# Optimization experiments

Hardware: AMD Instinct MI355X
Metric: run time of the kernel (lower is better)

## Reference

```python
"""Two-layer interleaved hybrid bidirectional encoder block.

Layer i uses token mixer (i mod 2): even layers use LongNet-style dilated sliding-window
attention (three dilation head groups merged by softmax-denominator weights, T5 relative
bias shared by all such layers). Odd layers use NATTEN-style 2-D neighbourhood attention
on a (ROWS x 64) token grid with a learned 2-D relative-position bias. Each layer is
pre-RMSNorm -> one combined input projection (q/k/v for every head group + SiLU gate path)
-> mixer (with per-head QK RMS-norm) -> output * silu(gate) -> one output projection
-> residual add. There is no separate channel mixer.

Inputs:  x (BATCH, SEQ, D_MODEL) float32 plus stacked per-layer parameters.
Output:  (BATCH, SEQ, D_MODEL).
"""
import math
import jax, jax.numpy as jnp
from jax import lax
import numpy as np

D_MODEL = 1024
BATCH = 8
SEQ = 4096
DEPTH = 2

HEAD_DIM = 64
N_HEADS = D_MODEL // HEAD_DIM
BRANCH_WIDTH = N_HEADS * HEAD_DIM
N_MIXERS = 2
DILATED_PAIRS = ((128, 1), (512, 4), (2048, 16))
N_DIL_GROUPS = len(DILATED_PAIRS)
T5_BUCKETS = 32
T5_MAX_DISTANCE = 1024
GRID_W = 64
NA_ROWS = 8
NA_COLS = 16
NA_COL_BLOCK = 16
NA_SLAB = NA_COL_BLOCK + NA_COLS
RMS_EPS = 1e-6
NEG_INF = -1e30
N_A_LAYERS = (DEPTH + N_MIXERS - 1) // N_MIXERS
N_B_LAYERS = DEPTH // N_MIXERS
A_IN_COLS = N_DIL_GROUPS * 3 * BRANCH_WIDTH + BRANCH_WIDTH
B_IN_COLS = 4 * BRANCH_WIDTH


def rms_norm(x, g):
    xf = x.astype(jnp.float32)
    y = xf * lax.rsqrt(jnp.mean(xf * xf, axis=-1, keepdims=True) + RMS_EPS)
    return (y * g.astype(jnp.float32)).astype(x.dtype)


def t5_bucket(rel):
    """Bidirectional T5 bucket of relative position rel = key - query (int32)."""
    half = T5_BUCKETS // 2
    max_exact = half // 2
    ret = jnp.where(rel > 0, half, 0)
    n = jnp.abs(rel)
    nf = jnp.maximum(n, 1).astype(jnp.float32)
    large = max_exact + (jnp.log(nf / max_exact) / math.log(T5_MAX_DISTANCE / max_exact)
                         * (half - max_exact)).astype(jnp.int32)
    large = jnp.minimum(large, half - 1)
    return ret + jnp.where(n < max_exact, n, large)


def _to_sub(t, dilation):
    b, s, h, dh = t.shape
    return t.reshape(b, s // dilation, dilation, h, dh).transpose(0, 2, 3, 1, 4)


def dilated_group_attention(q, k, v, bias_table, dilation, reach):
    """Centred dilated window: keys at offsets 0, +-d, ..., +-reach*d (strided gather by
    residue class), banded query blocks of length `reach` on each residue subsequence.
    q, k, v: (B, S, H, dh); bias_table: (H, T5_BUCKETS).
    Returns normalised output (B, S, H, dh) f32 and log-denominator (B, S, H) f32."""
    b, s, h, dh = q.shape
    length = s // dilation
    nb = -(-length // reach)
    lp = nb * reach
    qs = jnp.pad(_to_sub(q, dilation), ((0, 0), (0, 0), (0, 0), (0, lp - length), (0, 0)))
    kv_pad = ((0, 0), (0, 0), (0, 0), (reach, lp - length + reach), (0, 0))
    ks = jnp.pad(_to_sub(k, dilation), kv_pad)
    vs = jnp.pad(_to_sub(v, dilation), kv_pad)
    rel = np.arange(3 * reach)[None, :] - reach - np.arange(reach)[:, None]
    near = jnp.asarray(np.abs(rel) <= reach)
    bias = bias_table[:, t5_bucket(jnp.asarray(rel * dilation, dtype=jnp.int32))].astype(jnp.float32)
    scale = dh ** -0.5

    def block(i):
        start = i * reach
        qb = lax.dynamic_slice_in_dim(qs, start, reach, axis=3)
        kb = lax.dynamic_slice_in_dim(ks, start, 3 * reach, axis=3)
        vb = lax.dynamic_slice_in_dim(vs, start, 3 * reach, axis=3)
        key_pos = start - reach + jnp.arange(3 * reach)
        valid = near & ((key_pos >= 0) & (key_pos < length))[None, :]
        logits = jnp.einsum('brhqd,brhkd->brhqk', qb, kb).astype(jnp.float32) * scale + bias
        logits = jnp.where(valid, logits, NEG_INF)
        mx = jnp.max(logits, axis=-1, keepdims=True)
        p = jnp.exp(logits - mx)
        denom = jnp.sum(p, axis=-1)
        out = jnp.einsum('brhqk,brhkd->brhqd', p.astype(vb.dtype), vb).astype(jnp.float32) / denom[..., None]
        return out, mx[..., 0] + jnp.log(denom)

    out, lse = lax.map(block, jnp.arange(nb))
    out = out.transpose(1, 2, 3, 0, 4, 5).reshape(b, dilation, h, lp, dh)[:, :, :, :length]
    out = out.transpose(0, 3, 1, 2, 4).reshape(b, s, h, dh)
    lse = lse.transpose(1, 2, 3, 0, 4).reshape(b, dilation, h, lp)[:, :, :, :length]
    lse = lse.transpose(0, 3, 1, 2).reshape(b, s, h)
    return out, lse


def mixer_a(hn, w_in, w_out, q_gain, k_gain, t5_bias):
    """Dilated sliding-window attention, 3 dilation groups merged by denominators."""
    b, s, _ = hn.shape
    proj = hn @ w_in
    n_qkv = N_DIL_GROUPS * 3 * BRANCH_WIDTH
    qkv = proj[..., :n_qkv].reshape(b, s, N_DIL_GROUPS, 3, N_HEADS, HEAD_DIM)
    gate = proj[..., n_qkv:]
    outs, lses = [], []
    for g, (window, dilation) in enumerate(DILATED_PAIRS):
        q = rms_norm(qkv[:, :, g, 0], q_gain[g])
        k = rms_norm(qkv[:, :, g, 1], k_gain[g])
        v = qkv[:, :, g, 2]
        reach = (window // 2) // dilation
        o, lse = dilated_group_attention(q, k, v, t5_bias[g * N_HEADS:(g + 1) * N_HEADS],
                                         dilation, reach)
        outs.append(o)
        lses.append(lse)
    alpha = jax.nn.softmax(jnp.stack(lses), axis=0)
    y = jnp.sum(alpha[..., None] * jnp.stack(outs), axis=0)
    y = y.reshape(b, s, BRANCH_WIDTH).astype(hn.dtype) * jax.nn.silu(gate)
    return y @ w_out


def mixer_b(hn, w_in, w_out, q_gain, k_gain, rpb):
    """2-D neighbourhood attention over the (ROWS x GRID_W) grid with 2-D relative bias."""
    b, s, _ = hn.shape
    rows = s // GRID_W
    wr = min(NA_ROWS, rows)
    proj = hn @ w_in
    q, k, v, gate = jnp.split(proj, 4, axis=-1)
    q = rms_norm(q.reshape(b, s, N_HEADS, HEAD_DIM), q_gain) * (HEAD_DIM ** -0.5)
    k = rms_norm(k.reshape(b, s, N_HEADS, HEAD_DIM), k_gain)
    v = v.reshape(b, s, N_HEADS, HEAD_DIM)

    def to_grid(t):
        return t.reshape(b, rows, GRID_W, N_HEADS, HEAD_DIM).transpose(0, 3, 1, 2, 4)

    qg, kg, vg = to_grid(q), to_grid(k), to_grid(v)
    n_cb = GRID_W // NA_COL_BLOCK
    qcol = np.arange(GRID_W).reshape(n_cb, NA_COL_BLOCK)
    cstart = np.clip(qcol - NA_COLS // 2, 0, GRID_W - NA_COLS)
    slab0 = np.clip(np.arange(n_cb) * NA_COL_BLOCK - NA_COLS // 2, 0, GRID_W - NA_SLAB)
    slab_cols = slab0[:, None] + np.arange(NA_SLAB)
    kc = slab_cols[:, None, :]
    col_valid = jnp.asarray((kc >= cstart[..., None]) & (kc < cstart[..., None] + NA_COLS))
    col_idx = np.clip(kc - qcol[..., None], -(NA_COLS - 1), NA_COLS - 1) + NA_COLS - 1
    col_bias = rpb[:, :, col_idx].astype(jnp.float32)
    slab_cols_j = jnp.asarray(slab_cols)

    def row(r):
        rs = jnp.clip(r - wr // 2, 0, rows - wr)
        qr = lax.dynamic_index_in_dim(qg, r, axis=2, keepdims=False)
        qr = qr.reshape(b, N_HEADS, n_cb, NA_COL_BLOCK, HEAD_DIM)
        kr = lax.dynamic_slice_in_dim(kg, rs, wr, axis=2)[:, :, :, slab_cols_j, :]
        vr = lax.dynamic_slice_in_dim(vg, rs, wr, axis=2)[:, :, :, slab_cols_j, :]
        row_idx = rs + jnp.arange(wr) - r + NA_ROWS - 1
        bias = col_bias[:, row_idx].transpose(0, 2, 3, 1, 4)
        logits = jnp.einsum('bhcqd,bhrcjd->bhcqrj', qr, kr).astype(jnp.float32) + bias
        logits = jnp.where(col_valid[:, :, None, :], logits, NEG_INF)
        p = jax.nn.softmax(logits.reshape(b, N_HEADS, n_cb, NA_COL_BLOCK, wr * NA_SLAB), axis=-1)
        p = p.reshape(b, N_HEADS, n_cb, NA_COL_BLOCK, wr, NA_SLAB).astype(vr.dtype)
        out = jnp.einsum('bhcqrj,bhrcjd->bhcqd', p, vr)
        return out.reshape(b, N_HEADS, GRID_W, HEAD_DIM)

    out = lax.map(row, jnp.arange(rows))
    y = out.transpose(1, 0, 3, 2, 4).reshape(b, s, BRANCH_WIDTH).astype(hn.dtype)
    y = y * jax.nn.silu(gate)
    return y @ w_out


def setup_inputs(seed: int = 0) -> dict:
    key = jax.random.key(seed)
    ks = jax.random.split(key, 13)
    f32 = jnp.float32
    x = jax.random.normal(ks[0], (BATCH, SEQ, D_MODEL), f32)
    norm_gain = 1.0 + 0.02 * jax.random.normal(ks[1], (DEPTH, D_MODEL), f32)
    a_w_in = jax.random.normal(ks[2], (N_A_LAYERS, D_MODEL, A_IN_COLS), f32) * D_MODEL ** -0.5
    a_w_out = jax.random.normal(ks[3], (N_A_LAYERS, BRANCH_WIDTH, D_MODEL), f32) * BRANCH_WIDTH ** -0.5
    a_q_gain = 1.0 + 0.02 * jax.random.normal(ks[4], (N_A_LAYERS, N_DIL_GROUPS, HEAD_DIM), f32)
    a_k_gain = 1.0 + 0.02 * jax.random.normal(ks[5], (N_A_LAYERS, N_DIL_GROUPS, HEAD_DIM), f32)
    t5_bias = 0.1 * jax.random.normal(ks[6], (N_DIL_GROUPS * N_HEADS, T5_BUCKETS), f32)
    b_w_in = jax.random.normal(ks[7], (N_B_LAYERS, D_MODEL, B_IN_COLS), f32) * D_MODEL ** -0.5
    b_w_out = jax.random.normal(ks[8], (N_B_LAYERS, BRANCH_WIDTH, D_MODEL), f32) * BRANCH_WIDTH ** -0.5
    b_q_gain = 1.0 + 0.02 * jax.random.normal(ks[9], (N_B_LAYERS, HEAD_DIM), f32)
    b_k_gain = 1.0 + 0.02 * jax.random.normal(ks[10], (N_B_LAYERS, HEAD_DIM), f32)
    b_rpb = 0.1 * jax.random.normal(ks[11], (N_B_LAYERS, N_HEADS, 2 * NA_ROWS - 1, 2 * NA_COLS - 1), f32)
    return {"x": x, "norm_gain": norm_gain, "a_w_in": a_w_in, "a_w_out": a_w_out,
            "a_q_gain": a_q_gain, "a_k_gain": a_k_gain, "t5_bias": t5_bias,
            "b_w_in": b_w_in, "b_w_out": b_w_out, "b_q_gain": b_q_gain,
            "b_k_gain": b_k_gain, "b_rpb": b_rpb}


def reference(x, norm_gain, a_w_in, a_w_out, a_q_gain, a_k_gain, t5_bias,
              b_w_in, b_w_out, b_q_gain, b_k_gain, b_rpb):
    for i in range(DEPTH):
        hn = rms_norm(x, norm_gain[i])
        j = i // N_MIXERS
        if i % N_MIXERS == 0:
            y = mixer_a(hn, a_w_in[j], a_w_out[j], a_q_gain[j], a_k_gain[j], t5_bias)
        else:
            y = mixer_b(hn, b_w_in[j], b_w_out[j], b_q_gain[j], b_k_gain[j], b_rpb[j])
        x = x + y.astype(x.dtype)
    return x
```

## Files before the change

kernel.hip:

```cpp
#include <hip/hip_runtime.h>
#include <cstdio>
#include <cstdint>
namespace pg8 {
#define PG8_LAS __attribute__((address_space(3)))
typedef unsigned short bf16_t;
typedef short bf16x8 __attribute__((ext_vector_type(8)));
typedef float f32x4 __attribute__((ext_vector_type(4)));
typedef unsigned u32x4 __attribute__((ext_vector_type(4)));
typedef unsigned u32x2 __attribute__((ext_vector_type(2)));
constexpr int BM = 256, BK = 64, HALF = 128, HTB = HALF * BK * 2  , STAGE_BYTES = 8 * HTB, NXCD = 8, WGM = 8;

__host__ __device__ __forceinline__ int lds_byte(int r, int c) { const int st = (r >> 4) * 2 + (c >> 5), rr = r & 15, cc = c & 31, ob = rr * 64 + cc * 2; return st * 1024 + (ob ^ (((ob >> 9) & 1) << 5)); }
__host__ __device__ __forceinline__ void stage_rc(int b, int& R, int& C) { const int st = b / 1024, sb = b % 1024, swz = sb ^ (((sb >> 9) & 1) << 5); R = (st >> 1) * 16 + swz / 64; C = (st & 1) * 32 + (swz % 64) / 2; }
__host__ __device__ __forceinline__ int perm32(int rho) { const int n = rho >> 4, i = rho & 15; return 8 * (i >> 2) + 4 * n + (i & 3); }

struct Unit { int pm, pn; };
struct Gemm { const bf16_t* A; const bf16_t* Bt; int M, N, K; };

struct StaticOrder {
    int nM, nN, nwg, G, c;
    __host__ __device__ void init(int M, int N, int G_, int c_) { nM = M / BM; nN = N / BM; nwg = nM * nN; G = G_; c = c_; }
    __host__ __device__ bool next(int i, Unit& u) const {
        const long L = (long)i * G + c; if (L >= nwg) return false;
        int wgid = (int)L; { const int q = nwg / NXCD, r = nwg % NXCD, xcd = wgid % NXCD, off = wgid / NXCD; wgid = (xcd < r ? xcd * (q + 1) : r * (q + 1) + (xcd - r) * q) + off; }
        const int nig = WGM * nN, gid = wgid / nig, fm = gid * WGM, gsz = (nM - fm) < WGM ? (nM - fm) : WGM;
        u.pm = fm + ((wgid % nig) % gsz); u.pn = (wgid % nig) / gsz; return true;
    }
};

__device__ __forceinline__ unsigned cvt_pk_bf16(float lo, float hi) { unsigned r; asm volatile("v_cvt_pk_bf16_f32 %0, %1, %2" : "=v"(r) : "v"(lo), "v"(hi)); return r; }


constexpr float RMS_EPS = 1e-6f;
template <int MODE> struct EpiIn {
    static constexpr bool HEADMAP = true;
    bf16_t* qkv; size_t sec_stride; bf16_t* gate; const float* rs; const float* qg; const float* kg; int row_base; float qscale;
    __device__ __forceinline__ void operator()(const f32x4 (&acc)[2][2][4][2], const Unit& u, int wr, int wc, int fr, int fq) const {
        const int sec = u.pn >> 2, hq = u.pn & 3, h = hq * 4 + wc;
        int type, g = 0;
        if (MODE == 0) { if (sec == 9) type = 3; else { g = sec / 3; type = sec - 3 * g; } } else type = sec;
        const int shift = (MODE == 0) ? 2 * g : 0;
        f32x4 gv[2][2];
#pragma unroll
        for (int bj = 0; bj < 2; ++bj)
#pragma unroll
            for (int n = 0; n < 2; ++n) gv[bj][n] = (f32x4){1.f, 1.f, 1.f, 1.f};
        if (type < 2) {
            const float* gp = (type == 0 ? qg : kg) + (MODE == 0 ? g * 64 : 0) + 8 * fq;
            const float sc = (type == 0) ? qscale : 1.f;
#pragma unroll
            for (int bj = 0; bj < 2; ++bj)
#pragma unroll
                for (int n = 0; n < 2; ++n) gv[bj][n] = *(const f32x4*)(gp + 32 * bj + 4 * n) * sc;
        }
#pragma unroll
        for (int ai = 0; ai < 2; ++ai)
#pragma unroll
            for (int m = 0; m < 4; ++m) {
                const int r = u.pm * BM + ai * HALF + wr * 64 + m * 16 + fr;
                float rsv;
                if (MODE == 0) rsv = rs[row_base + r];
                else { const f32x4 pp = *(const f32x4*)(rs + (size_t)(row_base + r) * 16 + 4 * fq); float s = (pp[0] + pp[1]) + (pp[2] + pp[3]); s += __shfl_xor(s, 16); s += __shfl_xor(s, 32); rsv = __builtin_amdgcn_rsqf(s * (1.0f / 1024.0f) + RMS_EPS); }
                f32x4 v[2][2];
#pragma unroll
                for (int bj = 0; bj < 2; ++bj)
#pragma unroll
                    for (int n = 0; n < 2; ++n) v[bj][n] = acc[ai][bj][m][n] * rsv;
                if (type < 2) {
                    float ss = 0.f;
#pragma unroll
                    for (int bj = 0; bj < 2; ++bj)
#pragma unroll
                        for (int n = 0; n < 2; ++n) { const f32x4 x = v[bj][n]; ss += (x[0] * x[0] + x[1] * x[1]) + (x[2] * x[2] + x[3] * x[3]); }
                    ss += __shfl_xor(ss, 16); ss += __shfl_xor(ss, 32);
                    const float inv = __builtin_amdgcn_rsqf(ss * (1.0f / 64.0f) + RMS_EPS);
#pragma unroll
                    for (int bj = 0; bj < 2; ++bj)
#pragma unroll
                        for (int n = 0; n < 2; ++n) v[bj][n] = v[bj][n] * gv[bj][n] * inv;
                } else if (type == 3) {
#pragma unroll
                    for (int bj = 0; bj < 2; ++bj)
#pragma unroll
                        for (int n = 0; n < 2; ++n)
#pragma unroll
                            for (int i = 0; i < 4; ++i) { const float x = v[bj][n][i]; v[bj][n][i] = x * __builtin_amdgcn_rcpf(1.0f + __expf(-x)); }
                }
                bf16_t* p;
                if (type < 3) { const int t = r & 4095, bl = r >> 12; const int pos = ((t & ((1 << shift) - 1)) << (12 - shift)) | (t >> shift);
                    p = qkv + (size_t)sec * sec_stride + ((size_t)(bl * 16 + h) * 4096 + pos) * 64 + 8 * fq; }
                else p = gate + (size_t)r * 1024 + hq * 256 + wc * 64 + 8 * fq;
#pragma unroll
                for (int bj = 0; bj < 2; ++bj) { u32x4 w; w.x = cvt_pk_bf16(v[bj][0][0], v[bj][0][1]); w.y = cvt_pk_bf16(v[bj][0][2], v[bj][0][3]); w.z = cvt_pk_bf16(v[bj][1][0], v[bj][1][1]); w.w = cvt_pk_bf16(v[bj][1][2], v[bj][1][3]);
                    *(u32x4*)(p + 32 * bj) = w; }
            }
    }
};

struct EpiOut {
    static constexpr bool HEADMAP = false;
    const float* base; float* out; bf16_t* xb; float* part;
    __device__ __forceinline__ void operator()(const f32x4 (&acc)[2][2][4][2], const Unit& u, int wr, int wc, int fr, int fq) const {
#pragma unroll
        for (int ai = 0; ai < 2; ++ai)
#pragma unroll
            for (int m = 0; m < 4; ++m) {
                const int r = u.pm * BM + ai * HALF + wr * 64 + m * 16 + fr;
                const size_t off = (size_t)r * 1024 + u.pn * BM + wc * 32 + 4 * fq;
                float ss = 0.f;
#pragma unroll
                for (int bj = 0; bj < 2; ++bj)
#pragma unroll
                    for (int n = 0; n < 2; ++n) {
                        const f32x4 bs = *(const f32x4*)(base + off + bj * HALF + n * 16);
                        const f32x4 o = bs + acc[ai][bj][m][n];
                        *(f32x4*)(out + off + bj * HALF + n * 16) = o;
                        if (xb) { u32x2 w; w.x = cvt_pk_bf16(o[0], o[1]); w.y = cvt_pk_bf16(o[2], o[3]); *(u32x2*)(xb + off + bj * HALF + n * 16) = w; }
                        ss += (o[0] * o[0] + o[1] * o[1]) + (o[2] * o[2] + o[3] * o[3]);
                    }
                if (part) { ss += __shfl_xor(ss, 16); ss += __shfl_xor(ss, 32); if (fq == 0) part[(size_t)r * 16 + u.pn * 4 + wc] = ss; }
            }
    }
};

template <class Epi, class Sched, bool ALIGN_EPI>
__device__ __forceinline__ void gemm_phase(PG8_LAS unsigned char* lds, const Gemm g, const Sched& S, const Epi& E) {
    const int tid = threadIdx.x, wid = __builtin_amdgcn_readfirstlane(tid >> 6), lane = tid & 63, wr = wid >> 2, wc = wid & 3, fr = lane & 15, fq = lane >> 4;
    const int K = g.K, nt = K / BK;
    unsigned voffA[2], voffB[2];
#pragma unroll
    for (int i = 0; i < 2; ++i) { int R, C; stage_rc(tid * 16 + i * 8192, R, C);
        const int Rb = Epi::HEADMAP ? (64 * (R >> 5) + perm32(R & 31)) : R;
        voffA[i] = (unsigned)(R * K + C) * 2u; voffB[i] = (unsigned)(Rb * K + C) * 2u; }
    const size_t kstep = (size_t)(BK * 2);
    const size_t hstep = (size_t)HALF * K * 2;
    const size_t hstepB = Epi::HEADMAP ? (size_t)32 * K * 2 : hstep;
    const size_t tstep = 2 * hstep;
    const unsigned ldsw = (unsigned)wid * 1024u;
    const int aoff = lds_byte(wr * 64 + fr, fq * 8), boff = lds_byte(wc * 32 + fr, fq * 8);
#define PG8_SA(b, h) (((b) * 2 + (h)) * HTB)
#define PG8_SB(b, h) ((4 + (b) * 2 + (h)) * HTB)
#define PG8_STAGE(bufoff, gbase, voff) do { _Pragma("unroll") for (int _i = 0; _i < 2; ++_i) \
        __builtin_amdgcn_global_load_lds((const unsigned*)((const char*)(gbase) + (voff)[_i]), (PG8_LAS unsigned*)(lds + (bufoff) + ldsw + _i * 8192), 16, 0, 0); } while (0)
#define PG8_LDA(dst, b, h) do { _Pragma("unroll") for (int m = 0; m < 4; ++m) _Pragma("unroll") for (int k = 0; k < 2; ++k) dst[m][k] = *(const PG8_LAS bf16x8*)(lds + PG8_SA(b, h) + aoff + m * 2048 + k * 1024); } while (0)
#define PG8_LDB(dst, b, h) do { _Pragma("unroll") for (int n = 0; n < 2; ++n) _Pragma("unroll") for (int k = 0; k < 2; ++k) dst[n][k] = *(const PG8_LAS bf16x8*)(lds + PG8_SB(b, h) + boff + n * 2048 + k * 1024); } while (0)
#define PG8_MMA(ai, bj, At, Bt) do { __builtin_amdgcn_s_setprio(1); _Pragma("unroll") for (int m = 0; m < 4; ++m) _Pragma("unroll") for (int n = 0; n < 2; ++n) _Pragma("unroll") for (int k = 0; k < 2; ++k) \
        acc[ai][bj][m][n] = __builtin_amdgcn_mfma_f32_16x16x32_bf16(Bt[n][k], At[m][k], acc[ai][bj][m][n], 0, 0, 0); __builtin_amdgcn_s_setprio(0); } while (0)
#define PG8_WAIT_V(n) asm volatile("s_waitcnt vmcnt(" #n ")" ::: "memory")
#define PG8_WAIT_L(n) asm volatile("s_waitcnt lgkmcnt(" #n ")" ::: "memory")
#define PG8_BAR __builtin_amdgcn_s_barrier()
#define PG8_SCHED __builtin_amdgcn_sched_barrier(0)
    Unit cur, nxt; int ui = 0;
    if (!S.next(0, cur)) return;
    f32x4 acc[2][2][4][2];
#pragma unroll
    for (int a = 0; a < 2; ++a)
#pragma unroll
        for (int b = 0; b < 2; ++b)
#pragma unroll
            for (int m = 0; m < 4; ++m)
#pragma unroll
                for (int n = 0; n < 2; ++n) acc[a][b][m][n] = (f32x4){0.f, 0.f, 0.f, 0.f};
    bf16x8 At[4][2], B0[2][2], B1[2][2];
    const char* cA = (const char*)g.A + (size_t)cur.pm * tstep; const char* cB = (const char*)g.Bt + (size_t)cur.pn * tstep;
    PG8_STAGE(PG8_SB(0, 0), cB, voffB); PG8_STAGE(PG8_SB(0, 1), cB + hstepB, voffB); PG8_STAGE(PG8_SA(0, 0), cA, voffA); PG8_STAGE(PG8_SA(0, 1), cA + hstep, voffA);
    if (wr == 1) PG8_BAR;
    PG8_WAIT_V(2); PG8_BAR;
    PG8_STAGE(PG8_SB(1, 0), cB + kstep, voffB); PG8_STAGE(PG8_SA(1, 0), cA + kstep, voffA); PG8_STAGE(PG8_SB(1, 1), cB + hstepB + kstep, voffB);
    PG8_WAIT_V(6); PG8_BAR;
    for (;;) {
        const bool has_next = S.next(ui + 1, nxt);
        const char* nA = has_next ? (const char*)g.A + (size_t)nxt.pm * tstep : cA; const char* nB = has_next ? (const char*)g.Bt + (size_t)nxt.pn * tstep : cB;
        for (int t = 0; t < nt; t += 2) {
            const bool last = (t == nt - 2);
            const char* a1 = cA + (size_t)(t + 1) * kstep;
            const char* a2 = last ? nA : cA + (size_t)(t + 2) * kstep; const char* b2 = last ? nB : cB + (size_t)(t + 2) * kstep;
            const char* a3 = a2 + kstep; const char* b3 = b2 + kstep;
            PG8_LDB(B0, 0, 0); PG8_LDB(B1, 0, 1); PG8_SCHED; PG8_LDA(At, 0, 0); PG8_STAGE(PG8_SA(1, 1), a1 + hstep, voffA);
            PG8_WAIT_V(8); PG8_WAIT_L(0); PG8_BAR; PG8_MMA(0, 0, At, B0); PG8_MMA(0, 1, At, B1); PG8_BAR; PG8_SCHED;
            PG8_LDA(At, 0, 1); PG8_STAGE(PG8_SB(0, 0), b2, voffB); PG8_STAGE(PG8_SB(0, 1), b2 + hstepB, voffB); PG8_STAGE(PG8_SA(0, 0), a2, voffA);
            PG8_WAIT_V(8); PG8_WAIT_L(0); PG8_BAR; PG8_MMA(1, 0, At, B0); PG8_MMA(1, 1, At, B1); PG8_BAR; PG8_SCHED;
            PG8_LDB(B0, 1, 0); PG8_LDB(B1, 1, 1); PG8_SCHED; PG8_LDA(At, 1, 0); PG8_STAGE(PG8_SA(0, 1), a2 + hstep, voffA);
            PG8_WAIT_V(8); PG8_WAIT_L(0); PG8_BAR; PG8_MMA(0, 0, At, B0); PG8_MMA(0, 1, At, B1); PG8_BAR; PG8_SCHED;
            PG8_LDA(At, 1, 1); PG8_STAGE(PG8_SB(1, 0), b3, voffB); PG8_STAGE(PG8_SB(1, 1), b3 + hstepB, voffB); PG8_STAGE(PG8_SA(1, 0), a3, voffA);
            PG8_WAIT_V(8); PG8_WAIT_L(0); PG8_BAR; PG8_MMA(1, 0, At, B0); PG8_MMA(1, 1, At, B1); PG8_BAR; PG8_SCHED;
        }
        if constexpr (ALIGN_EPI) { if (wr == 0) PG8_BAR; }
        E(acc, cur, wr, wc, fr, fq);
        if (!has_next) break;
#pragma unroll
        for (int a = 0; a < 2; ++a)
#pragma unroll
            for (int b = 0; b < 2; ++b)
#pragma unroll
                for (int m = 0; m < 4; ++m)
#pragma unroll
                    for (int n = 0; n < 2; ++n) acc[a][b][m][n] = (f32x4){0.f, 0.f, 0.f, 0.f};
        cur = nxt; cA = nA; cB = nB; ++ui;
        if constexpr (ALIGN_EPI) { if (wr == 1) PG8_BAR; }
    }
    PG8_WAIT_V(0);
    if constexpr (!ALIGN_EPI) { if (wr == 0) PG8_BAR; }
    PG8_BAR;
#undef PG8_SA
#undef PG8_SB
#undef PG8_STAGE
#undef PG8_LDA
#undef PG8_LDB
#undef PG8_MMA
#undef PG8_WAIT_V
#undef PG8_WAIT_L
#undef PG8_BAR
#undef PG8_SCHED
}
}
constexpr int NWAVES = 8;
constexpr int BATCH = 8, SEQ = 4096, DM = 1024, NH = 16, HD = 64;
constexpr int MTOK = BATCH * SEQ;
constexpr int MHALF = MTOK / 2;
constexpr int NA_IN = 10240, NB_IN = 4096;
constexpr float LOG2E = 1.4426950408889634f;
constexpr float QSCALE = 0.125f * LOG2E;

constexpr size_t MiB = 1u << 20;
constexpr size_t WS_CTL = 0, CTL_ZERO_BYTES = 1 * MiB;
constexpr size_t WS_RSTD1 = 1 * MiB;
constexpr size_t WS_PART2 = 2 * MiB;
constexpr size_t WS_WAIN = 4 * MiB, WS_WAOUT = 24 * MiB, WS_WBIN = 26 * MiB, WS_WBOUT = 34 * MiB;
constexpr size_t WS_XB = 36 * MiB;
constexpr size_t WS_QKVA = 100 * MiB;
constexpr size_t SECA = (size_t)4 * NH * SEQ * HD;
constexpr size_t WS_GATEA = WS_QKVA + 9 * 32 * MiB;
constexpr size_t WS_X1B = 100 * MiB;
constexpr size_t WS_QKVB = 164 * MiB;
constexpr size_t SECB = (size_t)8 * NH * SEQ * HD;
constexpr size_t WS_GATEB = WS_QKVB + 3 * 64 * MiB;
constexpr size_t WS_END = 420 * MiB;
static_assert(WS_GATEA + 32 * MiB <= WS_END && WS_GATEB + 64 * MiB <= WS_END && WS_X1B + 64 * MiB <= WS_QKVB, "ws map");
constexpr int CW_BAR = 4096;

constexpr int RING_OFF = 0, RING_BYTES = 131072;
constexpr int LDSCTL_OFF = RING_BYTES, MISC_OFF = LDSCTL_OFF + 320;
constexpr int LDS_BYTES = 147456;

#define GAS __attribute__((address_space(1)))
#define LAS __attribute__((address_space(3)))
typedef unsigned short bf16;
typedef unsigned v4u __attribute__((ext_vector_type(4)));
typedef unsigned v2u __attribute__((ext_vector_type(2)));
typedef float f32x4 __attribute__((ext_vector_type(4)));
typedef short bf16x8 __attribute__((ext_vector_type(8)));
typedef GAS unsigned gu32;
#define RLX_AGENT __ATOMIC_RELAXED, __HIP_MEMORY_SCOPE_AGENT
#define LDS_WAIT() asm volatile("s_waitcnt lgkmcnt(0)" ::: "memory")
#define VM_WAIT() asm volatile("s_waitcnt vmcnt(0)" ::: "memory")
__device__ __forceinline__ unsigned f2bf(float f) { unsigned u = __builtin_bit_cast(unsigned, f); return (u + 0x7fffu + ((u >> 16) & 1u)) >> 16; }
__device__ __forceinline__ unsigned pk2(float lo, float hi) { return f2bf(lo) | (f2bf(hi) << 16); }
__device__ __forceinline__ float bf2f(unsigned short h) { return __builtin_bit_cast(float, (unsigned)h << 16); }

#define XB_TMO      128
#define XB_XCNT(j)  (256  + 64 * (j))
#define XB_XSUB(j)  (1280 + 64 * (j))
#define XB_XGEN(j)  (2304 + 64 * (j))
#define XB_TOP      3328
#define XB_TOPGEN   3392
#define XCD_BAR_WORDS 3456
#define XB_SPIN_CAP (1u << 18)
__device__ __forceinline__ unsigned xb_ld(unsigned* p)              { return __hip_atomic_load(p, __ATOMIC_RELAXED, __HIP_MEMORY_SCOPE_AGENT); }
__device__ __forceinline__ unsigned xb_add(unsigned* p, unsigned v) { return __hip_atomic_fetch_add(p, v, __ATOMIC_RELAXED, __HIP_MEMORY_SCOPE_AGENT); }
__device__ __forceinline__ unsigned xb_xcc_id() { return (unsigned)__builtin_amdgcn_s_getreg((3 << 11) | 20) & 0xFu; }
#define XB_SPIN(cond, bar) do { unsigned _sp = 0; while (cond) { __builtin_amdgcn_s_sleep(1); \
    if ((++_sp & 255u) == 0u) { if (xb_ld(&(bar)[XB_TMO])) break; if (_sp > XB_SPIN_CAP) { atomicAdd(&(bar)[XB_TMO], 1u); break; } } } } while (0)
struct XcdBarrier { unsigned* bar; unsigned x; volatile LAS unsigned* st; };
__device__ __forceinline__ XcdBarrier xcd_barrier_post(unsigned* bar, volatile LAS unsigned* st) {
    XcdBarrier b; b.bar = bar; b.x = xb_xcc_id(); b.st = st;
    if (threadIdx.x == 0) (void)xb_add(&bar[XB_XCNT(b.x)], 1u);
    return b;
}
__device__ __forceinline__ void xcd_barrier_complete(unsigned* bar, unsigned x, unsigned& nloc, unsigned& nx) {
    const unsigned G = gridDim.x * gridDim.y * gridDim.z;
    unsigned sum, cnt, mine, sp = 0u;
    for (;;) {
        sum = 0u; cnt = 0u; mine = 0u;
#pragma unroll
        for (unsigned j = 0; j < 16; ++j) { const unsigned c = xb_ld(&bar[XB_XCNT(j)]); sum += c; cnt += (c > 0u) ? 1u : 0u; mine = (j == x) ? c : mine; }
        if (sum == G) break;
        __builtin_amdgcn_s_sleep(1);
        if ((++sp & 255u) == 0u) { if (xb_ld(&bar[XB_TMO])) break; if (sp > XB_SPIN_CAP) { atomicAdd(&bar[XB_TMO], 1u); break; } }
    }
    nloc = mine > 0u ? mine : 1u; nx = cnt > 0u ? cnt : 1u;
}
__device__ __forceinline__ void xcd_barrier(const XcdBarrier& b) {
    asm volatile("s_waitcnt vmcnt(0)" ::: "memory");
    __syncthreads();
    if (threadIdx.x == 0) {
        unsigned* bar = b.bar;
        __builtin_amdgcn_s_waitcnt(0);
        unsigned nloc = b.st[0], nx = b.st[1];
        if (nloc == 0u) { xcd_barrier_complete(bar, b.x, nloc, nx); b.st[0] = nloc; b.st[1] = nx; }
        const unsigned old = xb_add(&bar[XB_XSUB(b.x)], 1u);
        const unsigned gen = old / nloc;
        if (old + 1u == (gen + 1u) * nloc) {
            __builtin_amdgcn_fence(__ATOMIC_RELEASE, "agent");
            asm volatile("s_waitcnt vmcnt(0)" ::: "memory");
            const unsigned og = xb_add(&bar[XB_TOP], 1u);
            const unsigned tg = og / nx;
            if (og + 1u == (tg + 1u) * nx) xb_add(&bar[XB_TOPGEN], 1u);
            else XB_SPIN(xb_ld(&bar[XB_TOPGEN]) == tg, bar);
            __builtin_amdgcn_fence(__ATOMIC_ACQUIRE, "agent");
            xb_add(&bar[XB_XGEN(b.x)], 1u);
            asm volatile("s_waitcnt vmcnt(0)" ::: "memory");
        } else {
            XB_SPIN(xb_ld(&bar[XB_XGEN(b.x)]) == gen, bar);
            __builtin_amdgcn_fence(__ATOMIC_ACQUIRE, "agent");
            asm volatile("s_waitcnt vmcnt(0)" ::: "memory");
        }
    }
    __syncthreads();
}

struct Frame {
    LAS unsigned char* lds;
    volatile LAS unsigned* MISC;
    gu32* ctl;
    int tid, lane, wave, vcu, G;
};

__device__ __forceinline__ float wave_sum(float v) {
#pragma unroll
    for (int o = 1; o < 64; o <<= 1) v += __shfl_xor(v, o);
    return v;
}
__device__ __forceinline__ void p0_transpose_item(const float* W, int K, int N, bf16* WT, const float* gk, LAS float* scr, int item, int lane) {
    const int nblk = N / 32, kb = item / nblk, nb = item % nblk, k0 = 64 * kb, n0 = 32 * nb;
#pragma unroll 8
    for (int i = 0; i < 32; ++i) { const int kk = 2 * i + (lane >> 5); const float gsc = gk ? gk[k0 + kk] : 1.0f; scr[kk * 33 + (lane & 31)] = W[(size_t)(k0 + kk) * N + n0 + (lane & 31)] * gsc; }
    LDS_WAIT(); asm volatile("" ::: "memory");
    const int c = lane & 7;
#pragma unroll
    for (int j = 0; j < 4; ++j) { const int n = (lane >> 3) + 8 * j; const LAS float* s = scr + (8 * c) * 33 + n;
        v4u o; o.x = pk2(s[0 * 33], s[1 * 33]); o.y = pk2(s[2 * 33], s[3 * 33]); o.z = pk2(s[4 * 33], s[5 * 33]); o.w = pk2(s[6 * 33], s[7 * 33]);
        *(GAS v4u*)(WT + (size_t)(n0 + n) * K + k0 + 8 * c) = o; }
    LDS_WAIT(); asm volatile("" ::: "memory");
}
__device__ __forceinline__ int t5_bucket_dev(int rel) {
    const int n = rel < 0 ? -rel : rel;
    const int b = n < 8 ? n : 8 + (n >= 15) + (n >= 27) + (n >= 50) + (n >= 91) + (n >= 167) + (n >= 305) + (n >= 559);
    return b + (rel > 0 ? 16 : 0);
}
namespace att {
typedef float f32x16 __attribute__((ext_vector_type(16)));
typedef short s16x4 __attribute__((ext_vector_type(4)));
typedef short v4i16_t __attribute__((ext_vector_type(4)));
typedef float f32x2_t __attribute__((ext_vector_type(2)));
typedef __bf16 bf16x2_t __attribute__((ext_vector_type(2)));
constexpr float NEG = -1e30f;
constexpr int ACC_PITCH = 136;
constexpr int ACC_OFF = 0, LACC_OFF = 512 * ACC_PITCH, TBL_OFF = LACC_OFF + 2048, TBL_BYTES = 4096, SCR_OFF = TBL_OFF + TBL_BYTES, VST_OFF = SCR_OFF + 256, LDS_END = VST_OFF + 8 * 4096;
static_assert(VST_OFF % 16 == 0 && LDS_END <= RING_BYTES, "attention LDS map");
__device__ __forceinline__ int rho(int t) { return t ^ ((t >> 5) & 15); }
__device__ __forceinline__ unsigned cvtpk(float lo, float hi) { f32x2_t v = {lo, hi}; bf16x2_t b = __builtin_convertvector(v, bf16x2_t); return __builtin_bit_cast(unsigned, b); }
__device__ __forceinline__ s16x4 vtr(const LAS char* p) { return __builtin_bit_cast(s16x4, __builtin_amdgcn_ds_read_tr16_b64_v4i16((LAS v4i16_t*)p)); }

template <bool CM>
__device__ __forceinline__ void attn_block(const bf16* qrow, const bf16* kt, const bf16* vt, int tstride, int nt, const LAS char* tb, const LAS char* tneg, int rlo, int rhi,
                                           const float (&cm)[16], LAS char* vst, int lane, f32x16& o0, f32x16& o1, float& lsum) {
    const int r32 = lane & 31, hi = lane >> 5;
    bf16x8 qr[4];
#pragma unroll
    for (int d0 = 0; d0 < 4; ++d0) qr[d0] = *(const bf16x8*)(qrow + d0 * 16 + hi * 8);
    o0 = f32x16{}; o1 = f32x16{}; lsum = 0.f;
    const LAS char* vrd = vst + ((lane >> 4) & 1) * 32 + (lane & 3) * 8 + (4 * hi + ((lane & 15) >> 2)) * 64;
    for (int t = 0; t < nt; ++t) {
        const bf16* kb = kt + (size_t)t * tstride + r32 * 64 + hi * 8;
        const bf16* vb = vt + (size_t)t * tstride + (lane >> 2) * 64 + (lane & 3) * 8;
        bf16x8 kf[4]; v4u vv[4];
#pragma unroll
        for (int d0 = 0; d0 < 4; ++d0) kf[d0] = *(const bf16x8*)(kb + d0 * 16);
#pragma unroll
        for (int pc = 0; pc < 4; ++pc) vv[pc] = *(const v4u*)(vb + (pc & 1) * 16 * 64 + (pc >> 1) * 32);
        const LAS char* ta = tb + 128 * t;
        if (CM) ta = (t >= rlo && t <= rhi) ? ta : tneg;
        f32x16 p;
#pragma unroll
        for (int r = 0; r < 16; ++r) { p[r] = *(const LAS float*)(ta + 4 * ((r & 3) + 8 * (r >> 2))); if (CM) p[r] += cm[r]; }
#pragma unroll
        for (int d0 = 0; d0 < 4; ++d0) p = __builtin_amdgcn_mfma_f32_32x32x16_bf16(kf[d0], qr[d0], p, 0, 0, 0);
#pragma unroll
        for (int r = 0; r < 16; ++r) { p[r] = __builtin_amdgcn_exp2f(p[r]); lsum += p[r]; }
        v4u pk0, pk1;
        pk0.x = cvtpk(p[0], p[1]); pk0.y = cvtpk(p[2], p[3]); pk0.z = cvtpk(p[4], p[5]); pk0.w = cvtpk(p[6], p[7]);
        pk1.x = cvtpk(p[8], p[9]); pk1.y = cvtpk(p[10], p[11]); pk1.z = cvtpk(p[12], p[13]); pk1.w = cvtpk(p[14], p[15]);
#pragma unroll
        for (int pc = 0; pc < 4; ++pc) *(LAS v4u*)(vst + pc * 1024 + lane * 16) = vv[pc];
#pragma unroll
        for (int dh = 0; dh < 2; ++dh)
#pragma unroll
            for (int s = 0; s < 2; ++s) {
                const s16x4 lo = vtr(vrd + dh * 2048 + s * 1024), hh = vtr(vrd + dh * 2048 + s * 1024 + 512);
                const bf16x8 vf = (bf16x8){lo[0], lo[1], lo[2], lo[3], hh[0], hh[1], hh[2], hh[3]};
                const bf16x8 pf = __builtin_bit_cast(bf16x8, s ? pk1 : pk0);
                if (dh == 0) o0 = __builtin_amdgcn_mfma_f32_32x32x16_bf16(vf, pf, o0, 0, 0, 0);
                else o1 = __builtin_amdgcn_mfma_f32_32x32x16_bf16(vf, pf, o1, 0, 0, 0);
            }
    }
}
template <bool FIRST>
__device__ __forceinline__ void acc_block(const f32x16& o0, const f32x16& o1, float lsum, LAS char* lds, int tloc, int lane) {
    const int hi = lane >> 5;
    LAS char* row = lds + ACC_OFF + rho(tloc) * ACC_PITCH + 8 * hi;
#pragma unroll
    for (int dh = 0; dh < 2; ++dh)
#pragma unroll
        for (int c4 = 0; c4 < 4; ++c4) {
            float v0 = dh ? o1[4 * c4] : o0[4 * c4], v1 = dh ? o1[4 * c4 + 1] : o0[4 * c4 + 1], v2 = dh ? o1[4 * c4 + 2] : o0[4 * c4 + 2], v3 = dh ? o1[4 * c4 + 3] : o0[4 * c4 + 3];
            LAS v2u* a = (LAS v2u*)(row + 64 * dh + 16 * c4);
            if (!FIRST) { const v2u old = *a; v0 += __builtin_bit_cast(float, old.x << 16); v1 += __builtin_bit_cast(float, old.x & 0xffff0000u); v2 += __builtin_bit_cast(float, old.y << 16); v3 += __builtin_bit_cast(float, old.y & 0xffff0000u); }
            v2u w; w.x = cvtpk(v0, v1); w.y = cvtpk(v2, v3); *a = w;
        }
    float l = lsum + __shfl_xor(lsum, 32);
    if (hi == 0) { LAS float* la = (LAS float*)(lds + LACC_OFF) + tloc; if (!FIRST) l += *la; *la = l; }
}
__device__ __forceinline__ void final_pass(LAS char* lds, const bf16* grow, bf16* yrow, int tid) {
#pragma unroll 2
    for (int it = 0; it < 8; ++it) {
        const int tloc = (tid >> 3) + 64 * it, c = tid & 7;
        const LAS char* row = lds + ACC_OFF + rho(tloc) * ACC_PITCH + 16 * c;
        const v2u a0 = *(const LAS v2u*)row, a1 = *(const LAS v2u*)(row + 8);
        const float inv = 1.0f / *((const LAS float*)(lds + LACC_OFF) + tloc);
        const v4u gw = *(const v4u*)(grow + (size_t)tloc * 1024 + 8 * c);
        v4u w;
        w.x = cvtpk(__builtin_bit_cast(float, a0.x << 16) * inv * __builtin_bit_cast(float, gw.x << 16), __builtin_bit_cast(float, a0.x & 0xffff0000u) * inv * __builtin_bit_cast(float, gw.x & 0xffff0000u));
        w.y = cvtpk(__builtin_bit_cast(float, a0.y << 16) * inv * __builtin_bit_cast(float, gw.y << 16), __builtin_bit_cast(float, a0.y & 0xffff0000u) * inv * __builtin_bit_cast(float, gw.y & 0xffff0000u));
        w.z = cvtpk(__builtin_bit_cast(float, a1.x << 16) * inv * __builtin_bit_cast(float, gw.z << 16), __builtin_bit_cast(float, a1.x & 0xffff0000u) * inv * __builtin_bit_cast(float, gw.z & 0xffff0000u));
        w.w = cvtpk(__builtin_bit_cast(float, a1.y << 16) * inv * __builtin_bit_cast(float, gw.w << 16), __builtin_bit_cast(float, a1.y & 0xffff0000u) * inv * __builtin_bit_cast(float, gw.w & 0xffff0000u));
        *(v4u*)(yrow + (size_t)tloc * 1024 + 8 * c) = w;
    }
}
__device__ __forceinline__ float wg_absmax(const float* p, int n, LAS float* scr, int tid) {
    float m = 0.f;
    for (int i = tid; i < n; i += NWAVES * 64) m = fmaxf(m, fabsf(p[i]));
#pragma unroll
    for (int o = 1; o < 64; o <<= 1) m = fmaxf(m, __shfl_xor(m, o));
    __syncthreads();
    if ((tid & 63) == 0) scr[tid >> 6] = m;
    __syncthreads();
    float r = scr[0];
#pragma unroll
    for (int i = 1; i < NWAVES; ++i) r = fmaxf(r, scr[i]);
    return r;
}

__device__ __forceinline__ void attn_a_phase(Frame& F, const bf16* qkv, const bf16* gate, bf16* y, const float* t5, const float* qg, const float* kg) {
    LAS char* lds = (LAS char*)F.lds;
    LAS float* scr = (LAS float*)(lds + SCR_OFF);
    int tid_ = threadIdx.x; asm volatile("" : "+v"(tid_));
    const int tid = tid_, lane = tid & 63, wave = __builtin_amdgcn_readfirstlane(tid >> 6);
    const float cshift = 64.0f * QSCALE * wg_absmax(qg, 192, scr, tid) * wg_absmax(kg, 192, scr, tid) + LOG2E * wg_absmax(t5, 48 * 32, scr, tid);
    const int NU = 4 * NH * 8, per = (NU + F.G - 1) / F.G;
    const float zero16[16] = {0.f, 0.f, 0.f, 0.f, 0.f, 0.f, 0.f, 0.f, 0.f, 0.f, 0.f, 0.f, 0.f, 0.f, 0.f, 0.f};
    for (int ui = 0; ui < per; ++ui) {
        const int u = F.vcu * per + ui; if (u >= NU) break;
        const int s = u & 7, h = (u >> 3) & 15, bl = u >> 7;
        for (int idx = tid; idx < 3 * 192; idx += NWAVES * 64) {
            const int g = idx / 192, rel = idx % 192 - 95; const int ar = rel < 0 ? -rel : rel;
            float v = NEG; if (ar <= 64) v = LOG2E * t5[(g * 16 + h) * 32 + t5_bucket_dev(rel << (2 * g))] - cshift;
            ((LAS float*)(lds + TBL_OFF))[idx] = v;
        }
        __syncthreads();
#pragma unroll 1
        for (int g = 2; g >= 0; --g) {
            const int sh = 2 * g, L = SEQ >> sh;
            const bf16* Qg = qkv + (size_t)(3 * g) * SECA + ((size_t)(bl * 16 + h) * 4096) * 64; const bf16* Kg = Qg + SECA; const bf16* Vg = Kg + SECA;
#pragma unroll 1
            for (int bb = 0; bb < 2; ++bb) {
                const int bi = 2 * wave + bb, res = bi >> (4 - sh), i = bi & ((16 >> sh) - 1);
                const int pos0 = ((512 * s) >> sh) + 32 * i;
                const int jlo = max(0, 2 - (pos0 >> 5)), jhi = min(4, 2 + ((L - 32 - pos0) >> 5)), nt = jhi - jlo + 1;
                const int q = lane & 31, hi = lane >> 5;
                const bf16* qrow = Qg + (size_t)(res * L + pos0 + q) * 64;
                const size_t krow0 = (size_t)(res * L + pos0 + 32 * (jlo - 2)) * 64;
                const LAS char* tb = lds + TBL_OFF + 4 * (g * 192 + 32 * jlo + 31 + 4 * hi - q);
                f32x16 o0, o1; float lsum;
                attn_block<false>(qrow, Kg + krow0, Vg + krow0, 2048, nt, tb, tb, 0, 0, zero16, lds + VST_OFF + wave * 4096, lane, o0, o1, lsum);
                const int tloc = ((32 * i + q) << sh) + res;
                if (g == 2) acc_block<true>(o0, o1, lsum, lds, tloc, lane); else acc_block<false>(o0, o1, lsum, lds, tloc, lane);
            }
            __syncthreads();
        }
        const size_t tok0 = (size_t)bl * 4096 + 512 * s;
        final_pass(lds, gate + tok0 * 1024 + h * 64, y + tok0 * 1024 + h * 64, tid);
        __syncthreads();
    }
}
__device__ __forceinline__ void attn_b_phase(Frame& F, const bf16* qkv, const bf16* gate, bf16* y, const float* rpb, const float* qg, const float* kg) {
    LAS char* lds = (LAS char*)F.lds;
    LAS float* scr = (LAS float*)(lds + SCR_OFF);
    int tid_ = threadIdx.x; asm volatile("" : "+v"(tid_));
    const int tid = tid_, lane = tid & 63, wave = __builtin_amdgcn_readfirstlane(tid >> 6);
    const float cshift = 64.0f * QSCALE * wg_absmax(qg, 64, scr, tid) * wg_absmax(kg, 64, scr, tid) + LOG2E * wg_absmax(rpb, NH * 15 * 31, scr, tid);
    const int NU = BATCH * NH * 8, per = (NU + F.G - 1) / F.G;
    for (int ui = 0; ui < per; ++ui) {
        const int u = F.vcu * per + ui; if (u >= NU) break;
        const int R = u & 7, h = (u >> 3) & 15, b = u >> 7;
        for (int idx = tid; idx < 640; idx += NWAVES * 64) {
            float v = NEG; const int e = idx - 16;
            if (e >= 0 && e < 480 && (e & 31) < 31) v = LOG2E * rpb[(h * 15 + (e >> 5)) * 31 + (e & 31)] - cshift;
            ((LAS float*)(lds + TBL_OFF))[idx] = v;
        }
        __syncthreads();
        const bf16* Qb = qkv + ((size_t)(b * 16 + h) * 4096) * 64; const bf16* Kb = Qb + SECB; const bf16* Vb = Kb + SECB;
#pragma unroll 1
        for (int bb = 0; bb < 2; ++bb) {
            const int bi = 2 * wave + bb, rp = bi >> 2, cb = bi & 3;
            const int gr0 = 8 * R + 2 * rp;
            const int q = lane & 31, hi = lane >> 5;
            const int grq = gr0 + (q >> 4), gcq = 16 * cb + (q & 15);
            const int tloc = (2 * rp + (q >> 4)) * 64 + gcq;
            const int kr0 = min(max(gr0 - 4, 0), 56), krl = min(max(gr0 + 1 - 4, 0), 56) + 7, nt = krl - kr0 + 1;
            const int slab0 = min(max(16 * cb - 8, 0), 32);
            const int rsq = min(max(grq - 4, 0), 56), rlo = rsq - kr0, rhi = rlo + 7;
            const int csq = min(max(gcq - 8, 0), 48);
            float cm[16];
#pragma unroll
            for (int r = 0; r < 16; ++r) { const int kc = slab0 + (r & 3) + 8 * (r >> 2) + 4 * hi; cm[r] = ((unsigned)(kc - csq) < 16u) ? 0.f : NEG; }
            const LAS char* tb = lds + TBL_OFF + 4 * (16 + (kr0 - grq + 7) * 32 + (slab0 + 4 * hi - gcq + 15));
            const LAS char* tneg = lds + TBL_OFF + 4 * 576;
            const size_t krow0 = (size_t)(kr0 * 64 + slab0) * 64;
            f32x16 o0, o1; float lsum;
            attn_block<true>(Qb + (size_t)(512 * R + tloc) * 64, Kb + krow0, Vb + krow0, 4096, nt, tb, tneg, rlo, rhi, cm, lds + VST_OFF + wave * 4096, lane, o0, o1, lsum);
            acc_block<true>(o0, o1, lsum, lds, tloc, lane);
        }
        __syncthreads();
        const size_t tok0 = (size_t)b * 4096 + 512 * R;
        final_pass(lds, gate + tok0 * 1024 + h * 64, y + tok0 * 1024 + h * 64, tid);
        __syncthreads();
    }
}
}
struct Args { const float* in[12]; float* out; unsigned char* ws; int ph_lo, ph_hi; };
__global__ void __launch_bounds__(NWAVES * 64, 2) fwd_kernel(Args args) {
    extern __shared__ __attribute__((aligned(16))) unsigned char lds[];
    Frame F;
    F.lds = (LAS unsigned char*)lds;
    F.MISC = (volatile LAS unsigned*)(F.lds + MISC_OFF);
    F.tid = threadIdx.x; F.lane = F.tid & 63; F.wave = __builtin_amdgcn_readfirstlane(F.tid >> 6);
    F.G = gridDim.x; { const int bx = blockIdx.x; F.vcu = (F.G % 8 == 0) ? (bx % 8) * (F.G / 8) + bx / 8 : bx; }
    unsigned char* ws = args.ws;
    F.ctl = (gu32*)(ws + WS_CTL);
    for (int u = F.tid; u < (LDS_BYTES - LDSCTL_OFF) / 4; u += NWAVES * 64) ((LAS unsigned*)(F.lds + LDSCTL_OFF))[u] = 0u;
    __syncthreads();
    XcdBarrier bar = xcd_barrier_post((unsigned*)(F.ctl + CW_BAR), F.MISC + 8);
    const int lo = args.ph_lo, hi = args.ph_hi;
#define IN(k) (lo <= (k) && (k) < hi)
#define BOTH(k) (IN(k) && IN((k) + 1))
    const float* x = args.in[0]; const float* norm_gain = args.in[1];
    bf16* XB = (bf16*)(ws + WS_XB);
    float* rstd1 = (float*)(ws + WS_RSTD1); float* part2 = (float*)(ws + WS_PART2);

    if (IN(0)) {
        LAS float* scr = (LAS float*)(F.lds + RING_OFF + F.wave * 16384);
        const int gw = F.vcu * NWAVES + F.wave, NGW = F.G * NWAVES;
        constexpr int I_AIN = (DM / 64) * (NA_IN / 32), I_O = (DM / 64) * (DM / 32), I_BIN = (DM / 64) * (NB_IN / 32);
        constexpr int NITEMS = I_AIN + I_O + I_BIN + I_O;
        for (int it = gw; it < NITEMS; it += NGW) {
            int r = it;
            if (r < I_AIN) { p0_transpose_item(args.in[2], DM, NA_IN, (bf16*)(ws + WS_WAIN), norm_gain, scr, r, F.lane); continue; } r -= I_AIN;
            if (r < I_O) { p0_transpose_item(args.in[3], DM, DM, (bf16*)(ws + WS_WAOUT), nullptr, scr, r, F.lane); continue; } r -= I_O;
            if (r < I_BIN) { p0_transpose_item(args.in[7], DM, NB_IN, (bf16*)(ws + WS_WBIN), norm_gain + DM, scr, r, F.lane); continue; } r -= I_BIN;
            p0_transpose_item(args.in[8], DM, DM, (bf16*)(ws + WS_WBOUT), nullptr, scr, r, F.lane);
        }
        for (int m = gw; m < MTOK; m += NGW) {
            const GAS f32x4* xr = (const GAS f32x4*)(x + (size_t)m * DM) + F.lane;
            f32x4 v[4]; float s = 0.f;
#pragma unroll
            for (int j = 0; j < 4; ++j) { v[j] = xr[64 * j]; s += (v[j].x * v[j].x + v[j].y * v[j].y) + (v[j].z * v[j].z + v[j].w * v[j].w); }
            s = wave_sum(s);
            if (F.lane == 0) rstd1[m] = __builtin_amdgcn_rsqf(s * (1.0f / DM) + pg8::RMS_EPS);
            GAS v2u* o8 = (GAS v2u*)(XB + (size_t)m * DM) + F.lane;
#pragma unroll
            for (int j = 0; j < 4; ++j) { v2u w; w.x = pk2(v[j].x, v[j].y); w.y = pk2(v[j].z, v[j].w); o8[64 * j] = w; }
        }
        if (BOTH(0)) xcd_barrier(bar);
    }
    for (int hf = 0; hf < 2; ++hf) {
        if (IN(1 + 2 * hf)) {
            pg8::Gemm g{XB + (size_t)hf * MHALF * DM, (const bf16*)(ws + WS_WAIN), MHALF, NA_IN, DM};
            pg8::StaticOrder S; S.init(MHALF, NA_IN, F.G, (int)blockIdx.x);
            pg8::EpiIn<0> E{(bf16*)(ws + WS_QKVA), SECA, (bf16*)(ws + WS_GATEA), rstd1, args.in[4], args.in[5], hf * MHALF, QSCALE};
            pg8::gemm_phase<pg8::EpiIn<0>, pg8::StaticOrder, true>(F.lds + RING_OFF, g, S, E);
            if (BOTH(1 + 2 * hf)) xcd_barrier(bar);
        }
        if (IN(2 + 2 * hf)) {
            att::attn_a_phase(F, (const bf16*)(ws + WS_QKVA), (const bf16*)(ws + WS_GATEA), XB + (size_t)hf * MHALF * DM, args.in[6], args.in[4], args.in[5]);
            if (BOTH(2 + 2 * hf)) xcd_barrier(bar);
        }
    }
    if (IN(5)) {
        pg8::Gemm g{XB, (const bf16*)(ws + WS_WAOUT), MTOK, DM, DM};
        pg8::StaticOrder S; S.init(MTOK, DM, F.G, (int)blockIdx.x);
        pg8::EpiOut E{x, args.out, (bf16*)(ws + WS_X1B), part2};
        pg8::gemm_phase<pg8::EpiOut, pg8::StaticOrder, true>(F.lds + RING_OFF, g, S, E);
        if (BOTH(5)) xcd_barrier(bar);
    }
    if (IN(6)) {
        pg8::Gemm g{(const bf16*)(ws + WS_X1B), (const bf16*)(ws + WS_WBIN), MTOK, NB_IN, DM};
        pg8::StaticOrder S; S.init(MTOK, NB_IN, F.G, (int)blockIdx.x);
        pg8::EpiIn<1> E{(bf16*)(ws + WS_QKVB), SECB, (bf16*)(ws + WS_GATEB), part2, args.in[9], args.in[10], 0, QSCALE};
        pg8::gemm_phase<pg8::EpiIn<1>, pg8::StaticOrder, true>(F.lds + RING_OFF, g, S, E);
        if (BOTH(6)) xcd_barrier(bar);
    }
    if (IN(7)) {
        att::attn_b_phase(F, (const bf16*)(ws + WS_QKVB), (const bf16*)(ws + WS_GATEB), XB, args.in[11], args.in[9], args.in[10]);
        if (BOTH(7)) xcd_barrier(bar);
    }
    if (IN(8)) {
        pg8::Gemm g{XB, (const bf16*)(ws + WS_WBOUT), MTOK, DM, DM};
        pg8::StaticOrder S; S.init(MTOK, DM, F.G, (int)blockIdx.x);
        pg8::EpiOut E{args.out, args.out, nullptr, nullptr};
        pg8::gemm_phase<pg8::EpiOut, pg8::StaticOrder, true>(F.lds + RING_OFF, g, S, E);
    }
#undef IN
#undef BOTH
}

extern "C" void kernel_launch(void* const* d_in, const int* in_sizes, int n_in, void* d_out, int out_size, void* d_ws, size_t ws_size, hipStream_t stream) {
    static int grid = 0;
    if (grid == 0) {
        if (n_in != 12 || in_sizes[0] != MTOK * DM || out_size != MTOK * DM || ws_size < WS_END) { fprintf(stderr, "kernel_launch: unexpected shapes / workspace (%d inputs, ws %zu)\n", n_in, ws_size); grid = -1; return; }
        int dev = 0, cus = 0, per_cu = 0;
        if (hipGetDevice(&dev) != hipSuccess || hipDeviceGetAttribute(&cus, hipDeviceAttributeMultiprocessorCount, dev) != hipSuccess) { grid = -1; return; }
        if (hipFuncSetAttribute((const void*)fwd_kernel, hipFuncAttributeMaxDynamicSharedMemorySize, LDS_BYTES) != hipSuccess) { fprintf(stderr, "kernel_launch: hipFuncSetAttribute failed\n"); grid = -1; return; }
        if (hipOccupancyMaxActiveBlocksPerMultiprocessor(&per_cu, (const void*)fwd_kernel, NWAVES * 64, LDS_BYTES) != hipSuccess || per_cu < 1) { fprintf(stderr, "kernel_launch: occupancy query says %d blocks per CU\n", per_cu); per_cu = 1; }
        (void)hipGetLastError();
        grid = cus;
    }
    if (grid < 0) return;
    (void)hipMemsetAsync((char*)d_ws + WS_CTL, 0, CTL_ZERO_BYTES, stream);
    Args a{};
    for (int i = 0; i < 12; ++i) a.in[i] = (const float*)d_in[i];
    a.out = (float*)d_out; a.ws = (unsigned char*)d_ws;
    a.ph_lo = 0; a.ph_hi = 9;
    void* kargs[] = {&a};
    hipError_t e = hipLaunchCooperativeKernel((const void*)fwd_kernel, dim3(grid), dim3(NWAVES * 64), kargs, LDS_BYTES, stream);
    if (e != hipSuccess) fprintf(stderr, "kernel_launch: cooperative launch failed: %s (grid %d)\n", hipGetErrorString(e), grid);
}
```

Baseline: 1.650 ms.

## Restructure attention phases with DMA-staged K/V, dual-query tiles, and DPP reductions

Rewrites both attention phases so K/V tiles are staged into LDS with global_load_lds DMA and prefetched across segments. Two query blocks now share each K/V tile, and the next unit's bias table and gate loads are overlapped with the current unit's compute. Cross-lane reductions move from shfl_xor to DPP and permlane swap builtins, and thread and lane ids come from mbcnt. LDS use grows to fit double-buffered tables and larger stages, which may lower occupancy. It also adds a disabled PROBE_REP phase-repeat hook.

```diff
diff --git a/kernel.hip b/kernel.hip
--- a/kernel.hip
+++ b/kernel.hip
@@ -1,6 +1,16 @@
+#define PROBE_REP -1
 #include <hip/hip_runtime.h>
 #include <cstdio>
 #include <cstdint>
+template <int CTRL> __device__ __forceinline__ float dpp_mov(float v) { return __int_as_float(__builtin_amdgcn_update_dpp(0, __float_as_int(v), CTRL, 0xF, 0xF, true)); }
+__device__ __forceinline__ void swap16(float v, float& a, float& b) { auto r = __builtin_amdgcn_permlane16_swap(__float_as_uint(v), __float_as_uint(v), false, false); const unsigned r0 = r[0], r1 = r[1]; a = __uint_as_float(r0); b = __uint_as_float(r1); }
+__device__ __forceinline__ void swap32(float v, float& a, float& b) { auto r = __builtin_amdgcn_permlane32_swap(__float_as_uint(v), __float_as_uint(v), false, false); const unsigned r0 = r[0], r1 = r[1]; a = __uint_as_float(r0); b = __uint_as_float(r1); }
+__device__ __forceinline__ float sum_x16(float v) { float a, b; swap16(v, a, b); return a + b; }
+__device__ __forceinline__ float sum_x32(float v) { float a, b; swap32(v, a, b); return a + b; }
+__device__ __forceinline__ float max_x16(float v) { float a, b; swap16(v, a, b); return fmaxf(a, b); }
+__device__ __forceinline__ float max_x32(float v) { float a, b; swap32(v, a, b); return fmaxf(a, b); }
+__device__ __forceinline__ float wave_sum(float v) { v += dpp_mov<0xB1>(v); v += dpp_mov<0x4E>(v); v += dpp_mov<0x141>(v); v += dpp_mov<0x140>(v); v = sum_x16(v); return sum_x32(v); }
+__device__ __forceinline__ float wave_max(float v) { v = fmaxf(v, dpp_mov<0xB1>(v)); v = fmaxf(v, dpp_mov<0x4E>(v)); v = fmaxf(v, dpp_mov<0x141>(v)); v = fmaxf(v, dpp_mov<0x140>(v)); v = max_x16(v); return max_x32(v); }
 namespace pg8 {
 #define PG8_LAS __attribute__((address_space(3)))
 typedef unsigned short bf16_t;
@@ -60,7 +70,7 @@
                 const int r = u.pm * BM + ai * HALF + wr * 64 + m * 16 + fr;
                 float rsv;
                 if (MODE == 0) rsv = rs[row_base + r];
-                else { const f32x4 pp = *(const f32x4*)(rs + (size_t)(row_base + r) * 16 + 4 * fq); float s = (pp[0] + pp[1]) + (pp[2] + pp[3]); s += __shfl_xor(s, 16); s += __shfl_xor(s, 32); rsv = __builtin_amdgcn_rsqf(s * (1.0f / 1024.0f) + RMS_EPS); }
+                else { const f32x4 pp = *(const f32x4*)(rs + (size_t)(row_base + r) * 16 + 4 * fq); float s = (pp[0] + pp[1]) + (pp[2] + pp[3]); s = sum_x16(s); s = sum_x32(s); rsv = __builtin_amdgcn_rsqf(s * (1.0f / 1024.0f) + RMS_EPS); }
                 f32x4 v[2][2];
 #pragma unroll
                 for (int bj = 0; bj < 2; ++bj)
@@ -72,7 +82,7 @@
                     for (int bj = 0; bj < 2; ++bj)
 #pragma unroll
                         for (int n = 0; n < 2; ++n) { const f32x4 x = v[bj][n]; ss += (x[0] * x[0] + x[1] * x[1]) + (x[2] * x[2] + x[3] * x[3]); }
-                    ss += __shfl_xor(ss, 16); ss += __shfl_xor(ss, 32);
+                    ss = sum_x16(ss); ss = sum_x32(ss);
                     const float inv = __builtin_amdgcn_rsqf(ss * (1.0f / 64.0f) + RMS_EPS);
 #pragma unroll
                     for (int bj = 0; bj < 2; ++bj)
@@ -118,14 +128,15 @@
                         if (xb) { u32x2 w; w.x = cvt_pk_bf16(o[0], o[1]); w.y = cvt_pk_bf16(o[2], o[3]); *(u32x2*)(xb + off + bj * HALF + n * 16) = w; }
                         ss += (o[0] * o[0] + o[1] * o[1]) + (o[2] * o[2] + o[3] * o[3]);
                     }
-                if (part) { ss += __shfl_xor(ss, 16); ss += __shfl_xor(ss, 32); if (fq == 0) part[(size_t)r * 16 + u.pn * 4 + wc] = ss; }
+                if (part) { ss = sum_x16(ss); ss = sum_x32(ss); if (fq == 0) part[(size_t)r * 16 + u.pn * 4 + wc] = ss; }
             }
     }
 };
 
 template <class Epi, class Sched, bool ALIGN_EPI>
-__device__ __forceinline__ void gemm_phase(PG8_LAS unsigned char* lds, const Gemm g, const Sched& S, const Epi& E) {
-    const int tid = threadIdx.x, wid = __builtin_amdgcn_readfirstlane(tid >> 6), lane = tid & 63, wr = wid >> 2, wc = wid & 3, fr = lane & 15, fq = lane >> 4;
+__device__ __forceinline__ void gemm_phase(PG8_LAS unsigned char* lds, const Gemm g, const Sched& S, const Epi& E, const int wave_) {
+    int tid_ = wave_ * 64 + (int)__builtin_amdgcn_mbcnt_hi(~0u, __builtin_amdgcn_mbcnt_lo(~0u, 0u)); asm volatile("" : "+v"(tid_));
+    const int tid = tid_, wid = __builtin_amdgcn_readfirstlane(tid >> 6), lane = tid & 63, wr = wid >> 2, wc = wid & 3, fr = lane & 15, fq = lane >> 4;
     const int K = g.K, nt = K / BK;
     unsigned voffA[2], voffB[2];
 #pragma unroll
@@ -240,8 +251,9 @@
 constexpr int CW_BAR = 4096;
 
 constexpr int RING_OFF = 0, RING_BYTES = 131072;
-constexpr int LDSCTL_OFF = RING_BYTES, MISC_OFF = LDSCTL_OFF + 320;
-constexpr int LDS_BYTES = 147456;
+constexpr int PHASE_LDS = 155648;
+constexpr int LDSCTL_OFF = PHASE_LDS, MISC_OFF = LDSCTL_OFF + 320;
+constexpr int LDS_BYTES = 159744;
 
 #define GAS __attribute__((address_space(1)))
 #define LAS __attribute__((address_space(3)))
@@ -258,6 +270,7 @@
 __device__ __forceinline__ unsigned pk2(float lo, float hi) { return f2bf(lo) | (f2bf(hi) << 16); }
 __device__ __forceinline__ float bf2f(unsigned short h) { return __builtin_bit_cast(float, (unsigned)h << 16); }
 
+__device__ __forceinline__ int lane_id() { return (int)__builtin_amdgcn_mbcnt_hi(~0u, __builtin_amdgcn_mbcnt_lo(~0u, 0u)); }
 #define XB_TMO      128
 #define XB_XCNT(j)  (256  + 64 * (j))
 #define XB_XSUB(j)  (1280 + 64 * (j))
@@ -271,10 +284,10 @@
 __device__ __forceinline__ unsigned xb_xcc_id() { return (unsigned)__builtin_amdgcn_s_getreg((3 << 11) | 20) & 0xFu; }
 #define XB_SPIN(cond, bar) do { unsigned _sp = 0; while (cond) { __builtin_amdgcn_s_sleep(1); \
     if ((++_sp & 255u) == 0u) { if (xb_ld(&(bar)[XB_TMO])) break; if (_sp > XB_SPIN_CAP) { atomicAdd(&(bar)[XB_TMO], 1u); break; } } } } while (0)
-struct XcdBarrier { unsigned* bar; unsigned x; volatile LAS unsigned* st; };
-__device__ __forceinline__ XcdBarrier xcd_barrier_post(unsigned* bar, volatile LAS unsigned* st) {
-    XcdBarrier b; b.bar = bar; b.x = xb_xcc_id(); b.st = st;
-    if (threadIdx.x == 0) (void)xb_add(&bar[XB_XCNT(b.x)], 1u);
+struct XcdBarrier { unsigned* bar; unsigned x; volatile LAS unsigned* st; int wave; };
+__device__ __forceinline__ XcdBarrier xcd_barrier_post(unsigned* bar, volatile LAS unsigned* st, int wave) {
+    XcdBarrier b; b.bar = bar; b.x = xb_xcc_id(); b.st = st; b.wave = wave;
+    if (wave == 0 && lane_id() == 0) (void)xb_add(&bar[XB_XCNT(b.x)], 1u);
     return b;
 }
 __device__ __forceinline__ void xcd_barrier_complete(unsigned* bar, unsigned x, unsigned& nloc, unsigned& nx) {
@@ -293,8 +306,8 @@
 __device__ __forceinline__ void xcd_barrier(const XcdBarrier& b) {
     asm volatile("s_waitcnt vmcnt(0)" ::: "memory");
     __syncthreads();
-    if (threadIdx.x == 0) {
-        unsigned* bar = b.bar;
+    if (b.wave == 0 && lane_id() == 0) {
+        unsigned* bar = b.bar; asm volatile("" : "+s"(bar));
         __builtin_amdgcn_s_waitcnt(0);
         unsigned nloc = b.st[0], nx = b.st[1];
         if (nloc == 0u) { xcd_barrier_complete(bar, b.x, nloc, nx); b.st[0] = nloc; b.st[1] = nx; }
@@ -326,11 +339,6 @@
     int tid, lane, wave, vcu, G;
 };
 
-__device__ __forceinline__ float wave_sum(float v) {
-#pragma unroll
-    for (int o = 1; o < 64; o <<= 1) v += __shfl_xor(v, o);
-    return v;
-}
 __device__ __forceinline__ void p0_transpose_item(const float* W, int K, int N, bf16* WT, const float* gk, LAS float* scr, int item, int lane) {
     const int nblk = N / 32, kb = item / nblk, nb = item % nblk, k0 = 64 * kb, n0 = 32 * nb;
 #pragma unroll 8
@@ -356,57 +364,115 @@
 typedef __bf16 bf16x2_t __attribute__((ext_vector_type(2)));
 constexpr float NEG = -1e30f;
 constexpr int ACC_PITCH = 136;
-constexpr int ACC_OFF = 0, LACC_OFF = 512 * ACC_PITCH, TBL_OFF = LACC_OFF + 2048, TBL_BYTES = 4096, SCR_OFF = TBL_OFF + TBL_BYTES, VST_OFF = SCR_OFF + 256, LDS_END = VST_OFF + 8 * 4096;
-static_assert(VST_OFF % 16 == 0 && LDS_END <= RING_BYTES, "attention LDS map");
+constexpr int ACC_OFF = 0, LACC_OFF = 512 * ACC_PITCH, TBL_OFF = LACC_OFF + 2048, TBL_BYTES = 4096  , SCR_OFF = TBL_OFF + 2 * TBL_BYTES, VST_OFF = SCR_OFF + 256, STAGE_BYTES = 8192, LDS_END = VST_OFF + 8 * STAGE_BYTES;
+static_assert(VST_OFF % 16 == 0 && LDS_END <= PHASE_LDS, "attention LDS map");
 __device__ __forceinline__ int rho(int t) { return t ^ ((t >> 5) & 15); }
 __device__ __forceinline__ unsigned cvtpk(float lo, float hi) { f32x2_t v = {lo, hi}; bf16x2_t b = __builtin_convertvector(v, bf16x2_t); return __builtin_bit_cast(unsigned, b); }
 __device__ __forceinline__ s16x4 vtr(const LAS char* p) { return __builtin_bit_cast(s16x4, __builtin_amdgcn_ds_read_tr16_b64_v4i16((LAS v4i16_t*)p)); }
 
+struct Seg {
+    const bf16* qA; const bf16* qB;
+    const bf16* kt; const bf16* vt;
+    const LAS char* tbA; const LAS char* tbB; const LAS char* tneg;
+    int tstride, nt, aHi, bLo, bHi;
+    int raLo, rbLo;
+    int tlocA, tlocB;
+    int first, dual;
+};
+struct St { bf16x8 qA[4], qB[4]; };
+struct Lay { unsigned kOffE, kOffO, vOff; int rdK[4]; int vrd; };
+__device__ __forceinline__ void lay_init(Lay& L, int lane) {
+    const int l3 = (lane >> 3) & 1, l4 = (lane >> 4) & 1, l5 = (lane >> 5) & 1, c7 = lane & 7;
+    const unsigned rows = 1024u * l3 + 512u * l5 + 256u * l4;
+    L.kOffE = rows + 16u * (unsigned)(c7 ^ (4 * l5 + 2 * l4));
+    L.kOffO = rows + 128u + 16u * (unsigned)(c7 ^ (4 * l5 + 2 * l4 + 1));
+    L.vOff = (unsigned)((lane >> 2) * 128 + (lane & 3) * 16);
+    const int r32 = lane & 31, hi = lane >> 5, kp = (r32 & ~9) | ((r32 & 1) << 3) | ((r32 >> 3) & 1), m = r32 & 7;
+#pragma unroll
+    for (int d0 = 0; d0 < 4; ++d0) L.rdK[d0] = 128 * kp + 16 * ((2 * d0 + hi) ^ m);
+    L.vrd = 4096 + ((lane >> 4) & 1) * 32 + (lane & 3) * 8 + (4 * hi + ((lane & 15) >> 2)) * 64;
+}
+#define ATT_GLDS(g, l) __builtin_amdgcn_global_load_lds((const unsigned*)(g), (LAS unsigned*)(l), 16, 0, 0)
+__device__ __forceinline__ void dma_tile(const bf16* kt, const bf16* vt, LAS char* stage, const Lay& L) {
+    const char* kb = (const char*)kt; const char* vb = (const char*)vt + L.vOff;
+    ATT_GLDS(kb + L.kOffE, stage); ATT_GLDS(kb + L.kOffO, stage + 1024); ATT_GLDS(kb + L.kOffE + 2048, stage + 2048); ATT_GLDS(kb + L.kOffO + 2048, stage + 3072);
+    ATT_GLDS(vb, stage + 4096); ATT_GLDS(vb + 2048, stage + 5120); ATT_GLDS(vb + 64, stage + 6144); ATT_GLDS(vb + 2048 + 64, stage + 7168);
+}
+__device__ __forceinline__ void seg_start(const Seg& s, St& st, int lane) {
+    const int hi = lane >> 5;
+#pragma unroll
+    for (int d0 = 0; d0 < 4; ++d0) { st.qA[d0] = *(const bf16x8*)(s.qA + d0 * 16 + hi * 8); st.qB[d0] = *(const bf16x8*)(s.qB + d0 * 16 + hi * 8); }
+}
 template <bool CM>
-__device__ __forceinline__ void attn_block(const bf16* qrow, const bf16* kt, const bf16* vt, int tstride, int nt, const LAS char* tb, const LAS char* tneg, int rlo, int rhi,
-                                           const float (&cm)[16], LAS char* vst, int lane, f32x16& o0, f32x16& o1, float& lsum) {
-    const int r32 = lane & 31, hi = lane >> 5;
-    bf16x8 qr[4];
-#pragma unroll
-    for (int d0 = 0; d0 < 4; ++d0) qr[d0] = *(const bf16x8*)(qrow + d0 * 16 + hi * 8);
-    o0 = f32x16{}; o1 = f32x16{}; lsum = 0.f;
-    const LAS char* vrd = vst + ((lane >> 4) & 1) * 32 + (lane & 3) * 8 + (4 * hi + ((lane & 15) >> 2)) * 64;
+__device__ __forceinline__ void cinit(f32x16& p, const LAS char* tb, const LAS char* tneg, int t, int rlo, const float (&cm)[16]) {
+    const LAS char* ta = tb + 128 * t;
+    if (CM) ta = ((unsigned)(t - rlo) < 8u) ? ta : tneg;
+#pragma unroll
+    for (int r = 0; r < 16; ++r) { p[r] = *(const LAS float*)(ta + 4 * ((r & 3) + 8 * (r >> 2))); if (CM) p[r] += cm[r]; }
+}
+__device__ __forceinline__ void softmax_pack(f32x16& p, float& lsum, bf16x8& pf0, bf16x8& pf1) {
+#pragma unroll
+    for (int r = 0; r < 16; ++r) { p[r] = __builtin_amdgcn_exp2f(p[r]); lsum += p[r]; }
+    v4u pk0, pk1;
+    pk0.x = cvtpk(p[0], p[1]); pk0.y = cvtpk(p[2], p[3]); pk0.z = cvtpk(p[4], p[5]); pk0.w = cvtpk(p[6], p[7]);
+    pk1.x = cvtpk(p[8], p[9]); pk1.y = cvtpk(p[10], p[11]); pk1.z = cvtpk(p[12], p[13]); pk1.w = cvtpk(p[14], p[15]);
+    pf0 = __builtin_bit_cast(bf16x8, pk0); pf1 = __builtin_bit_cast(bf16x8, pk1);
+}
+template <bool CM>
+__device__ __forceinline__ void tile_step(int t, const bf16x8 (&kf)[4], const bf16x8 (&vf)[4], const bf16x8 (&q)[4], const LAS char* tb, const LAS char* tneg, int rlo,
+                                          const float (&cm)[16], f32x16& o0, f32x16& o1, float& lsum) {
+    f32x16 p; cinit<CM>(p, tb, tneg, t, rlo, cm);
+#pragma unroll
+    for (int d0 = 0; d0 < 4; ++d0) p = __builtin_amdgcn_mfma_f32_32x32x16_bf16(kf[d0], q[d0], p, 0, 0, 0);
+    bf16x8 pf0, pf1; softmax_pack(p, lsum, pf0, pf1);
+    o0 = __builtin_amdgcn_mfma_f32_32x32x16_bf16(vf[0], pf0, o0, 0, 0, 0);
+    o0 = __builtin_amdgcn_mfma_f32_32x32x16_bf16(vf[1], pf1, o0, 0, 0, 0);
+    o1 = __builtin_amdgcn_mfma_f32_32x32x16_bf16(vf[2], pf0, o1, 0, 0, 0);
+    o1 = __builtin_amdgcn_mfma_f32_32x32x16_bf16(vf[3], pf1, o1, 0, 0, 0);
+}
+template <bool CM>
+__device__ __forceinline__ void tile_step2(int t, const bf16x8 (&kf)[4], const bf16x8 (&vf)[4], const St& st, const Seg& s, const float (&cm)[16],
+                                           f32x16& oA0, f32x16& oA1, float& lA, f32x16& oB0, f32x16& oB1, float& lB) {
+    f32x16 pA, pB; cinit<CM>(pA, s.tbA, s.tneg, t, s.raLo, cm); cinit<CM>(pB, s.tbB, s.tneg, t, s.rbLo, cm);
+#pragma unroll
+    for (int d0 = 0; d0 < 4; ++d0) pA = __builtin_amdgcn_mfma_f32_32x32x16_bf16(kf[d0], st.qA[d0], pA, 0, 0, 0);
+#pragma unroll
+    for (int d0 = 0; d0 < 4; ++d0) pB = __builtin_amdgcn_mfma_f32_32x32x16_bf16(kf[d0], st.qB[d0], pB, 0, 0, 0);
+    bf16x8 pf0, pf1; softmax_pack(pA, lA, pf0, pf1);
+    oA0 = __builtin_amdgcn_mfma_f32_32x32x16_bf16(vf[0], pf0, oA0, 0, 0, 0);
+    oA0 = __builtin_amdgcn_mfma_f32_32x32x16_bf16(vf[1], pf1, oA0, 0, 0, 0);
+    oA1 = __builtin_amdgcn_mfma_f32_32x32x16_bf16(vf[2], pf0, oA1, 0, 0, 0);
+    oA1 = __builtin_amdgcn_mfma_f32_32x32x16_bf16(vf[3], pf1, oA1, 0, 0, 0);
+    bf16x8 pg0, pg1; softmax_pack(pB, lB, pg0, pg1);
+    oB0 = __builtin_amdgcn_mfma_f32_32x32x16_bf16(vf[0], pg0, oB0, 0, 0, 0);
+    oB0 = __builtin_amdgcn_mfma_f32_32x32x16_bf16(vf[1], pg1, oB0, 0, 0, 0);
+    oB1 = __builtin_amdgcn_mfma_f32_32x32x16_bf16(vf[2], pg0, oB1, 0, 0, 0);
+    oB1 = __builtin_amdgcn_mfma_f32_32x32x16_bf16(vf[3], pg1, oB1, 0, 0, 0);
+}
+template <bool CM>
+__device__ __forceinline__ void seg_run(const Seg& s, const St& st, const Lay& L, const bf16* nkt, const bf16* nvt, const float (&cm)[16], LAS char* stage,
+                                        f32x16& oA0, f32x16& oA1, float& lA, f32x16& oB0, f32x16& oB1, float& lB) {
+    oA0 = f32x16{}; oA1 = f32x16{}; lA = 0.f; oB0 = f32x16{}; oB1 = f32x16{}; lB = 0.f;
+    const int nt = s.nt, ntl = nt - 1;
+    const int aHi = min(s.aHi, ntl), bLo = s.bLo, bHi = min(s.bHi, ntl);
+#pragma unroll 1
     for (int t = 0; t < nt; ++t) {
-        const bf16* kb = kt + (size_t)t * tstride + r32 * 64 + hi * 8;
-        const bf16* vb = vt + (size_t)t * tstride + (lane >> 2) * 64 + (lane & 3) * 8;
-        bf16x8 kf[4]; v4u vv[4];
-#pragma unroll
-        for (int d0 = 0; d0 < 4; ++d0) kf[d0] = *(const bf16x8*)(kb + d0 * 16);
-#pragma unroll
-        for (int pc = 0; pc < 4; ++pc) vv[pc] = *(const v4u*)(vb + (pc & 1) * 16 * 64 + (pc >> 1) * 32);
-        const LAS char* ta = tb + 128 * t;
-        if (CM) ta = (t >= rlo && t <= rhi) ? ta : tneg;
-        f32x16 p;
-#pragma unroll
-        for (int r = 0; r < 16; ++r) { p[r] = *(const LAS float*)(ta + 4 * ((r & 3) + 8 * (r >> 2))); if (CM) p[r] += cm[r]; }
-#pragma unroll
-        for (int d0 = 0; d0 < 4; ++d0) p = __builtin_amdgcn_mfma_f32_32x32x16_bf16(kf[d0], qr[d0], p, 0, 0, 0);
-#pragma unroll
-        for (int r = 0; r < 16; ++r) { p[r] = __builtin_amdgcn_exp2f(p[r]); lsum += p[r]; }
-        v4u pk0, pk1;
-        pk0.x = cvtpk(p[0], p[1]); pk0.y = cvtpk(p[2], p[3]); pk0.z = cvtpk(p[4], p[5]); pk0.w = cvtpk(p[6], p[7]);
-        pk1.x = cvtpk(p[8], p[9]); pk1.y = cvtpk(p[10], p[11]); pk1.z = cvtpk(p[12], p[13]); pk1.w = cvtpk(p[14], p[15]);
-#pragma unroll
-        for (int pc = 0; pc < 4; ++pc) *(LAS v4u*)(vst + pc * 1024 + lane * 16) = vv[pc];
-#pragma unroll
-        for (int dh = 0; dh < 2; ++dh)
-#pragma unroll
-            for (int s = 0; s < 2; ++s) {
-                const s16x4 lo = vtr(vrd + dh * 2048 + s * 1024), hh = vtr(vrd + dh * 2048 + s * 1024 + 512);
-                const bf16x8 vf = (bf16x8){lo[0], lo[1], lo[2], lo[3], hh[0], hh[1], hh[2], hh[3]};
-                const bf16x8 pf = __builtin_bit_cast(bf16x8, s ? pk1 : pk0);
-                if (dh == 0) o0 = __builtin_amdgcn_mfma_f32_32x32x16_bf16(vf, pf, o0, 0, 0, 0);
-                else o1 = __builtin_amdgcn_mfma_f32_32x32x16_bf16(vf, pf, o1, 0, 0, 0);
-            }
-    }
-}
-template <bool FIRST>
-__device__ __forceinline__ void acc_block(const f32x16& o0, const f32x16& o1, float lsum, LAS char* lds, int tloc, int lane) {
+        asm volatile("s_waitcnt vmcnt(0)" ::: "memory");
+        bf16x8 kf[4], vf[4];
+#pragma unroll
+        for (int d0 = 0; d0 < 4; ++d0) kf[d0] = *(const LAS bf16x8*)(stage + L.rdK[d0]);
+#pragma unroll
+        for (int i_ = 0; i_ < 4; ++i_) { const s16x4 lo_ = vtr(stage + L.vrd + i_ * 1024), hh_ = vtr(stage + L.vrd + i_ * 1024 + 512); vf[i_] = (bf16x8){lo_[0], lo_[1], lo_[2], lo_[3], hh_[0], hh_[1], hh_[2], hh_[3]}; }
+        asm volatile("s_waitcnt lgkmcnt(0)" ::: "memory");
+        if (t < ntl) dma_tile(s.kt + (size_t)(t + 1) * s.tstride, s.vt + (size_t)(t + 1) * s.tstride, stage, L);
+        else if (nkt) dma_tile(nkt, nvt, stage, L);
+        const bool a_ = (t <= aHi), b_ = (t >= bLo && t <= bHi);
+        if (a_ && b_) tile_step2<CM>(t, kf, vf, st, s, cm, oA0, oA1, lA, oB0, oB1, lB);
+        else if (a_) tile_step<CM>(t, kf, vf, st.qA, s.tbA, s.tneg, s.raLo, cm, oA0, oA1, lA);
+        else if (b_) tile_step<CM>(t, kf, vf, st.qB, s.tbB, s.tneg, s.rbLo, cm, oB0, oB1, lB);
+    }
+}
+__device__ __forceinline__ void acc_block(const bool FIRST, const f32x16& o0, const f32x16& o1, float lsum, LAS char* lds, int tloc, int lane) {
     const int hi = lane >> 5;
     LAS char* row = lds + ACC_OFF + rho(tloc) * ACC_PITCH + 8 * hi;
 #pragma unroll
@@ -418,30 +484,33 @@
             if (!FIRST) { const v2u old = *a; v0 += __builtin_bit_cast(float, old.x << 16); v1 += __builtin_bit_cast(float, old.x & 0xffff0000u); v2 += __builtin_bit_cast(float, old.y << 16); v3 += __builtin_bit_cast(float, old.y & 0xffff0000u); }
             v2u w; w.x = cvtpk(v0, v1); w.y = cvtpk(v2, v3); *a = w;
         }
-    float l = lsum + __shfl_xor(lsum, 32);
+    float l = sum_x32(lsum);
     if (hi == 0) { LAS float* la = (LAS float*)(lds + LACC_OFF) + tloc; if (!FIRST) l += *la; *la = l; }
 }
-__device__ __forceinline__ void final_pass(LAS char* lds, const bf16* grow, bf16* yrow, int tid) {
-#pragma unroll 2
+__device__ __forceinline__ void gate_load(v4u (&gw)[8], const bf16* grow, int tid) {
+#pragma unroll
+    for (int it = 0; it < 8; ++it) gw[it] = *(const v4u*)(grow + (size_t)((tid >> 3) + 64 * it) * 1024 + 8 * (tid & 7));
+}
+__device__ __forceinline__ void final_store(const v4u (&gw)[8], LAS char* lds, bf16* yrow, int tid) {
+#pragma unroll
     for (int it = 0; it < 8; ++it) {
         const int tloc = (tid >> 3) + 64 * it, c = tid & 7;
         const LAS char* row = lds + ACC_OFF + rho(tloc) * ACC_PITCH + 16 * c;
         const v2u a0 = *(const LAS v2u*)row, a1 = *(const LAS v2u*)(row + 8);
-        const float inv = 1.0f / *((const LAS float*)(lds + LACC_OFF) + tloc);
-        const v4u gw = *(const v4u*)(grow + (size_t)tloc * 1024 + 8 * c);
+        const float inv = __builtin_amdgcn_rcpf(*((const LAS float*)(lds + LACC_OFF) + tloc));
+        const v4u g = gw[it];
         v4u w;
-        w.x = cvtpk(__builtin_bit_cast(float, a0.x << 16) * inv * __builtin_bit_cast(float, gw.x << 16), __builtin_bit_cast(float, a0.x & 0xffff0000u) * inv * __builtin_bit_cast(float, gw.x & 0xffff0000u));
-        w.y = cvtpk(__builtin_bit_cast(float, a0.y << 16) * inv * __builtin_bit_cast(float, gw.y << 16), __builtin_bit_cast(float, a0.y & 0xffff0000u) * inv * __builtin_bit_cast(float, gw.y & 0xffff0000u));
-        w.z = cvtpk(__builtin_bit_cast(float, a1.x << 16) * inv * __builtin_bit_cast(float, gw.z << 16), __builtin_bit_cast(float, a1.x & 0xffff0000u) * inv * __builtin_bit_cast(float, gw.z & 0xffff0000u));
-        w.w = cvtpk(__builtin_bit_cast(float, a1.y << 16) * inv * __builtin_bit_cast(float, gw.w << 16), __builtin_bit_cast(float, a1.y & 0xffff0000u) * inv * __builtin_bit_cast(float, gw.w & 0xffff0000u));
+        w.x = cvtpk(__builtin_bit_cast(float, a0.x << 16) * inv * __builtin_bit_cast(float, g.x << 16), __builtin_bit_cast(float, a0.x & 0xffff0000u) * inv * __builtin_bit_cast(float, g.x & 0xffff0000u));
+        w.y = cvtpk(__builtin_bit_cast(float, a0.y << 16) * inv * __builtin_bit_cast(float, g.y << 16), __builtin_bit_cast(float, a0.y & 0xffff0000u) * inv * __builtin_bit_cast(float, g.y & 0xffff0000u));
+        w.z = cvtpk(__builtin_bit_cast(float, a1.x << 16) * inv * __builtin_bit_cast(float, g.z << 16), __builtin_bit_cast(float, a1.x & 0xffff0000u) * inv * __builtin_bit_cast(float, g.z & 0xffff0000u));
+        w.w = cvtpk(__builtin_bit_cast(float, a1.y << 16) * inv * __builtin_bit_cast(float, g.w << 16), __builtin_bit_cast(float, a1.y & 0xffff0000u) * inv * __builtin_bit_cast(float, g.w & 0xffff0000u));
         *(v4u*)(yrow + (size_t)tloc * 1024 + 8 * c) = w;
     }
 }
 __device__ __forceinline__ float wg_absmax(const float* p, int n, LAS float* scr, int tid) {
     float m = 0.f;
     for (int i = tid; i < n; i += NWAVES * 64) m = fmaxf(m, fabsf(p[i]));
-#pragma unroll
-    for (int o = 1; o < 64; o <<= 1) m = fmaxf(m, __shfl_xor(m, o));
+    m = wave_max(m);
     __syncthreads();
     if ((tid & 63) == 0) scr[tid >> 6] = m;
     __syncthreads();
@@ -451,91 +520,141 @@
     return r;
 }
 
+__device__ __forceinline__ void seg_a(Seg& sg, int u, int si, int tblbuf, const bf16* qkv, LAS char* lds, int lane, int wave) {
+    const int s = u & 7, h = (u >> 3) & 15, bl = u >> 7;
+    const int g = (si < 2) ? 2 : 3 - si, bb = (si < 2) ? si : 0;
+    const bool dual = (g < 2);
+    const int sh = 2 * g, L = SEQ >> sh;
+    const int bi = 2 * wave + bb, res = bi >> (4 - sh), i = bi & ((16 >> sh) - 1);
+    const int pos0 = ((512 * s) >> sh) + 32 * i;
+    const int T0 = max(0, 2 - (pos0 >> 5)), T1 = min(dual ? 5 : 4, 2 + ((L - 32 - pos0) >> 5));
+    const int q = lane & 31, hi = lane >> 5;
+    const bf16* Qg = qkv + (size_t)(3 * g) * SECA + ((size_t)(bl * 16 + h) * 4096) * 64;
+    sg.qA = Qg + (size_t)(res * L + pos0 + q) * 64; sg.qB = dual ? sg.qA + 32 * 64 : sg.qA;
+    const size_t krow0 = (size_t)(res * L + pos0 + 32 * (T0 - 2)) * 64;
+    sg.kt = Qg + SECA + krow0; sg.vt = Qg + 2 * SECA + krow0;
+    sg.tbA = lds + TBL_OFF + tblbuf * TBL_BYTES + 4 * (g * 192 + 32 * T0 + 31 + 4 * hi - q); sg.tbB = sg.tbA - 128; sg.tneg = sg.tbA;
+    sg.tstride = 2048; sg.nt = T1 - T0 + 1; sg.aHi = 4 - T0; sg.bLo = dual ? 1 - T0 : 1; sg.bHi = dual ? T1 - T0 : 0;
+    sg.raLo = 0; sg.rbLo = 0;
+    sg.tlocA = ((32 * i + q) << sh) + res; sg.tlocB = ((32 * i + 32 + q) << sh) + res;
+    sg.first = (g == 2) ? 1 : 0; sg.dual = dual ? 1 : 0;
+}
+__device__ __forceinline__ void tbl_a(int u, int tblbuf, const float* t5, float cshift, LAS char* lds, int tid) {
+    const int h = (u >> 3) & 15;
+    for (int idx = tid; idx < 3 * 192; idx += NWAVES * 64) {
+        const int g = idx / 192, rel = idx % 192 - 95; const int ar = rel < 0 ? -rel : rel;
+        float v = NEG; if (ar <= 64) v = LOG2E * t5[(g * 16 + h) * 32 + t5_bucket_dev(rel << (2 * g))] - cshift;
+        ((LAS float*)(lds + TBL_OFF + tblbuf * TBL_BYTES))[idx] = v;
+    }
+}
 __device__ __forceinline__ void attn_a_phase(Frame& F, const bf16* qkv, const bf16* gate, bf16* y, const float* t5, const float* qg, const float* kg) {
     LAS char* lds = (LAS char*)F.lds;
     LAS float* scr = (LAS float*)(lds + SCR_OFF);
-    int tid_ = threadIdx.x; asm volatile("" : "+v"(tid_));
+    int tid_ = F.wave * 64 + lane_id(); asm volatile("" : "+v"(tid_));
     const int tid = tid_, lane = tid & 63, wave = __builtin_amdgcn_readfirstlane(tid >> 6);
     const float cshift = 64.0f * QSCALE * wg_absmax(qg, 192, scr, tid) * wg_absmax(kg, 192, scr, tid) + LOG2E * wg_absmax(t5, 48 * 32, scr, tid);
-    const int NU = 4 * NH * 8, per = (NU + F.G - 1) / F.G;
+    const int NU = 4 * NH * 8, per = (NU + F.G - 1) / F.G, u0 = F.vcu * per, nu = min(per, NU - u0);
+    if (nu <= 0) return;
     const float zero16[16] = {0.f, 0.f, 0.f, 0.f, 0.f, 0.f, 0.f, 0.f, 0.f, 0.f, 0.f, 0.f, 0.f, 0.f, 0.f, 0.f};
-    for (int ui = 0; ui < per; ++ui) {
-        const int u = F.vcu * per + ui; if (u >= NU) break;
+    LAS char* stage = lds + VST_OFF + wave * STAGE_BYTES;
+    Lay L; lay_init(L, lane);
+    tbl_a(u0, 0, t5, cshift, lds, tid);
+    __syncthreads();
+    Seg cur; St st;
+    seg_a(cur, u0, 0, 0, qkv, lds, lane, wave); seg_start(cur, st, lane); dma_tile(cur.kt, cur.vt, stage, L);
+#pragma unroll 1
+    for (int ui = 0; ui < nu; ++ui) {
+        const int u = u0 + ui;
+#pragma unroll 1
+        for (int si = 0; si < 4; ++si) {
+            Seg nxt = cur;
+            const bool more = (si < 3) || (ui + 1 < nu);
+            if (more) { if (si < 3) seg_a(nxt, u, si + 1, ui & 1, qkv, lds, lane, wave); else seg_a(nxt, u + 1, 0, (ui + 1) & 1, qkv, lds, lane, wave); }
+            f32x16 oA0, oA1, oB0, oB1; float lA, lB;
+            seg_run<false>(cur, st, L, more ? nxt.kt : nullptr, nxt.vt, zero16, stage, oA0, oA1, lA, oB0, oB1, lB);
+            if (more) seg_start(nxt, st, lane);
+            if ((si == 0 && ui > 0) || si >= 2) __syncthreads();
+            acc_block(cur.first != 0, oA0, oA1, lA, lds, cur.tlocA, lane);
+            if (cur.dual) acc_block(false, oB0, oB1, lB, lds, cur.tlocB, lane);
+            cur = nxt;
+        }
+        if (ui + 1 < nu) tbl_a(u + 1, (ui + 1) & 1, t5, cshift, lds, tid);
         const int s = u & 7, h = (u >> 3) & 15, bl = u >> 7;
-        for (int idx = tid; idx < 3 * 192; idx += NWAVES * 64) {
-            const int g = idx / 192, rel = idx % 192 - 95; const int ar = rel < 0 ? -rel : rel;
-            float v = NEG; if (ar <= 64) v = LOG2E * t5[(g * 16 + h) * 32 + t5_bucket_dev(rel << (2 * g))] - cshift;
-            ((LAS float*)(lds + TBL_OFF))[idx] = v;
-        }
+        const size_t tok0 = (size_t)bl * 4096 + 512 * s;
+        int tidf = tid; asm volatile("" : "+v"(tidf));
+        v4u gw[8]; gate_load(gw, gate + tok0 * 1024 + h * 64, tidf);
         __syncthreads();
-#pragma unroll 1
-        for (int g = 2; g >= 0; --g) {
-            const int sh = 2 * g, L = SEQ >> sh;
-            const bf16* Qg = qkv + (size_t)(3 * g) * SECA + ((size_t)(bl * 16 + h) * 4096) * 64; const bf16* Kg = Qg + SECA; const bf16* Vg = Kg + SECA;
-#pragma unroll 1
-            for (int bb = 0; bb < 2; ++bb) {
-                const int bi = 2 * wave + bb, res = bi >> (4 - sh), i = bi & ((16 >> sh) - 1);
-                const int pos0 = ((512 * s) >> sh) + 32 * i;
-                const int jlo = max(0, 2 - (pos0 >> 5)), jhi = min(4, 2 + ((L - 32 - pos0) >> 5)), nt = jhi - jlo + 1;
-                const int q = lane & 31, hi = lane >> 5;
-                const bf16* qrow = Qg + (size_t)(res * L + pos0 + q) * 64;
-                const size_t krow0 = (size_t)(res * L + pos0 + 32 * (jlo - 2)) * 64;
-                const LAS char* tb = lds + TBL_OFF + 4 * (g * 192 + 32 * jlo + 31 + 4 * hi - q);
-                f32x16 o0, o1; float lsum;
-                attn_block<false>(qrow, Kg + krow0, Vg + krow0, 2048, nt, tb, tb, 0, 0, zero16, lds + VST_OFF + wave * 4096, lane, o0, o1, lsum);
-                const int tloc = ((32 * i + q) << sh) + res;
-                if (g == 2) acc_block<true>(o0, o1, lsum, lds, tloc, lane); else acc_block<false>(o0, o1, lsum, lds, tloc, lane);
-            }
-            __syncthreads();
-        }
-        const size_t tok0 = (size_t)bl * 4096 + 512 * s;
-        final_pass(lds, gate + tok0 * 1024 + h * 64, y + tok0 * 1024 + h * 64, tid);
-        __syncthreads();
+        final_store(gw, lds, y + tok0 * 1024 + h * 64, tidf);
+    }
+    asm volatile("s_waitcnt vmcnt(0)" ::: "memory");
+}
+__device__ __forceinline__ void seg_b(Seg& sg, int u, int tblbuf, const bf16* qkv, LAS char* lds, int lane, int wave) {
+    const int R = u & 7, h = (u >> 3) & 15, b = u >> 7;
+    const bf16* Qb = qkv + ((size_t)(b * 16 + h) * 4096) * 64;
+    const int cb = wave & 3, gr0 = 8 * R + 4 * (wave >> 2);
+    const int q = lane & 31, hi = lane >> 5;
+    const int gcq = 16 * cb + (q & 15);
+    const int grA = gr0 + (q >> 4), grB = grA + 2;
+    sg.tlocA = (4 * (wave >> 2) + (q >> 4)) * 64 + gcq; sg.tlocB = sg.tlocA + 128;
+    const int kr0 = min(max(gr0 - 4, 0), 56), krl = min(max(gr0 + 3 - 4, 0), 56) + 7;
+    sg.nt = krl - kr0 + 1; sg.aHi = min(max(gr0 + 1 - 4, 0), 56) + 7 - kr0; sg.bLo = min(max(gr0 + 2 - 4, 0), 56) - kr0; sg.bHi = sg.nt - 1;
+    const int slab0 = min(max(16 * cb - 8, 0), 32);
+    sg.raLo = min(max(grA - 4, 0), 56) - kr0; sg.rbLo = min(max(grB - 4, 0), 56) - kr0;
+    sg.tbA = lds + TBL_OFF + tblbuf * TBL_BYTES + 4 * (16 + (kr0 - grA + 7) * 32 + (slab0 + 4 * hi - gcq + 15)); sg.tbB = sg.tbA - 2 * 128;
+    sg.tneg = lds + TBL_OFF + tblbuf * TBL_BYTES + 4 * 576;
+    const size_t krow0 = (size_t)(kr0 * 64 + slab0) * 64;
+    sg.qA = Qb + (size_t)(512 * R + sg.tlocA) * 64; sg.qB = sg.qA + 128 * 64;
+    sg.kt = Qb + SECB + krow0; sg.vt = Qb + 2 * SECB + krow0;
+    sg.tstride = 4096; sg.first = 1; sg.dual = 1;
+}
+__device__ __forceinline__ void tbl_b(int u, int tblbuf, const float* rpb, float cshift, LAS char* lds, int tid) {
+    const int h = (u >> 3) & 15;
+    for (int idx = tid; idx < 640; idx += NWAVES * 64) {
+        float v = NEG; const int e = idx - 16;
+        if (e >= 0 && e < 480 && (e & 31) < 31) v = LOG2E * rpb[(h * 15 + (e >> 5)) * 31 + (e & 31)] - cshift;
+        ((LAS float*)(lds + TBL_OFF + tblbuf * TBL_BYTES))[idx] = v;
     }
 }
 __device__ __forceinline__ void attn_b_phase(Frame& F, const bf16* qkv, const bf16* gate, bf16* y, const float* rpb, const float* qg, const float* kg) {
     LAS char* lds = (LAS char*)F.lds;
     LAS float* scr = (LAS float*)(lds + SCR_OFF);
-    int tid_ = threadIdx.x; asm volatile("" : "+v"(tid_));
+    int tid_ = F.wave * 64 + lane_id(); asm volatile("" : "+v"(tid_));
     const int tid = tid_, lane = tid & 63, wave = __builtin_amdgcn_readfirstlane(tid >> 6);
     const float cshift = 64.0f * QSCALE * wg_absmax(qg, 64, scr, tid) * wg_absmax(kg, 64, scr, tid) + LOG2E * wg_absmax(rpb, NH * 15 * 31, scr, tid);
-    const int NU = BATCH * NH * 8, per = (NU + F.G - 1) / F.G;
-    for (int ui = 0; ui < per; ++ui) {
-        const int u = F.vcu * per + ui; if (u >= NU) break;
+    const int NU = BATCH * NH * 8, per = (NU + F.G - 1) / F.G, u0 = F.vcu * per, nu = min(per, NU - u0);
+    if (nu <= 0) return;
+    float cm[16];
+    { const int cb = wave & 3, q = lane & 31, hi = lane >> 5, gcq = 16 * cb + (q & 15), slab0 = min(max(16 * cb - 8, 0), 32), csq = min(max(gcq - 8, 0), 48);
+#pragma unroll
+      for (int r = 0; r < 16; ++r) { const int kc = slab0 + (r & 3) + 8 * (r >> 2) + 4 * hi; cm[r] = ((unsigned)(kc - csq) < 16u) ? 0.f : NEG; } }
+    LAS char* stage = lds + VST_OFF + wave * STAGE_BYTES;
+    Lay L; lay_init(L, lane);
+    tbl_b(u0, 0, rpb, cshift, lds, tid);
+    __syncthreads();
+    Seg cur; St st;
+    seg_b(cur, u0, 0, qkv, lds, lane, wave); seg_start(cur, st, lane); dma_tile(cur.kt, cur.vt, stage, L);
+#pragma unroll 1
+    for (int ui = 0; ui < nu; ++ui) {
+        const int u = u0 + ui;
+        Seg nxt = cur;
+        const bool more = (ui + 1 < nu);
+        if (more) seg_b(nxt, u + 1, (ui + 1) & 1, qkv, lds, lane, wave);
+        f32x16 oA0, oA1, oB0, oB1; float lA, lB;
+        seg_run<true>(cur, st, L, more ? nxt.kt : nullptr, nxt.vt, cm, stage, oA0, oA1, lA, oB0, oB1, lB);
+        if (more) seg_start(nxt, st, lane);
+        if (ui > 0) __syncthreads();
+        acc_block(true, oA0, oA1, lA, lds, cur.tlocA, lane);
+        acc_block(true, oB0, oB1, lB, lds, cur.tlocB, lane);
+        cur = nxt;
+        if (more) tbl_b(u + 1, (ui + 1) & 1, rpb, cshift, lds, tid);
         const int R = u & 7, h = (u >> 3) & 15, b = u >> 7;
-        for (int idx = tid; idx < 640; idx += NWAVES * 64) {
-            float v = NEG; const int e = idx - 16;
-            if (e >= 0 && e < 480 && (e & 31) < 31) v = LOG2E * rpb[(h * 15 + (e >> 5)) * 31 + (e & 31)] - cshift;
-            ((LAS float*)(lds + TBL_OFF))[idx] = v;
-        }
+        const size_t tok0 = (size_t)b * 4096 + 512 * R;
+        int tidf = tid; asm volatile("" : "+v"(tidf));
+        v4u gw[8]; gate_load(gw, gate + tok0 * 1024 + h * 64, tidf);
         __syncthreads();
-        const bf16* Qb = qkv + ((size_t)(b * 16 + h) * 4096) * 64; const bf16* Kb = Qb + SECB; const bf16* Vb = Kb + SECB;
-#pragma unroll 1
-        for (int bb = 0; bb < 2; ++bb) {
-            const int bi = 2 * wave + bb, rp = bi >> 2, cb = bi & 3;
-            const int gr0 = 8 * R + 2 * rp;
-            const int q = lane & 31, hi = lane >> 5;
-            const int grq = gr0 + (q >> 4), gcq = 16 * cb + (q & 15);
-            const int tloc = (2 * rp + (q >> 4)) * 64 + gcq;
-            const int kr0 = min(max(gr0 - 4, 0), 56), krl = min(max(gr0 + 1 - 4, 0), 56) + 7, nt = krl - kr0 + 1;
-            const int slab0 = min(max(16 * cb - 8, 0), 32);
-            const int rsq = min(max(grq - 4, 0), 56), rlo = rsq - kr0, rhi = rlo + 7;
-            const int csq = min(max(gcq - 8, 0), 48);
-            float cm[16];
-#pragma unroll
-            for (int r = 0; r < 16; ++r) { const int kc = slab0 + (r & 3) + 8 * (r >> 2) + 4 * hi; cm[r] = ((unsigned)(kc - csq) < 16u) ? 0.f : NEG; }
-            const LAS char* tb = lds + TBL_OFF + 4 * (16 + (kr0 - grq + 7) * 32 + (slab0 + 4 * hi - gcq + 15));
-            const LAS char* tneg = lds + TBL_OFF + 4 * 576;
-            const size_t krow0 = (size_t)(kr0 * 64 + slab0) * 64;
-            f32x16 o0, o1; float lsum;
-            attn_block<true>(Qb + (size_t)(512 * R + tloc) * 64, Kb + krow0, Vb + krow0, 4096, nt, tb, tneg, rlo, rhi, cm, lds + VST_OFF + wave * 4096, lane, o0, o1, lsum);
-            acc_block<true>(o0, o1, lsum, lds, tloc, lane);
-        }
-        __syncthreads();
-        const size_t tok0 = (size_t)b * 4096 + 512 * R;
-        final_pass(lds, gate + tok0 * 1024 + h * 64, y + tok0 * 1024 + h * 64, tid);
-        __syncthreads();
-    }
+        final_store(gw, lds, y + tok0 * 1024 + h * 64, tidf);
+    }
+    asm volatile("s_waitcnt vmcnt(0)" ::: "memory");
 }
 }
 struct Args { const float* in[12]; float* out; unsigned char* ws; int ph_lo, ph_hi; };
@@ -544,21 +663,27 @@
     Frame F;
     F.lds = (LAS unsigned char*)lds;
     F.MISC = (volatile LAS unsigned*)(F.lds + MISC_OFF);
-    F.tid = threadIdx.x; F.lane = F.tid & 63; F.wave = __builtin_amdgcn_readfirstlane(F.tid >> 6);
+    F.wave = __builtin_amdgcn_readfirstlane(threadIdx.x >> 6); F.lane = lane_id(); F.tid = F.wave * 64 + F.lane;
     F.G = gridDim.x; { const int bx = blockIdx.x; F.vcu = (F.G % 8 == 0) ? (bx % 8) * (F.G / 8) + bx / 8 : bx; }
     unsigned char* ws = args.ws;
     F.ctl = (gu32*)(ws + WS_CTL);
     for (int u = F.tid; u < (LDS_BYTES - LDSCTL_OFF) / 4; u += NWAVES * 64) ((LAS unsigned*)(F.lds + LDSCTL_OFF))[u] = 0u;
     __syncthreads();
-    XcdBarrier bar = xcd_barrier_post((unsigned*)(F.ctl + CW_BAR), F.MISC + 8);
+    XcdBarrier bar = xcd_barrier_post((unsigned*)(F.ctl + CW_BAR), F.MISC + 8, F.wave);
     const int lo = args.ph_lo, hi = args.ph_hi;
+#ifndef PROBE_REP
+#define PROBE_REP (-1)
+#endif
+#define NREP(k) (((k) == PROBE_REP) ? 2 : 1)
 #define IN(k) (lo <= (k) && (k) < hi)
 #define BOTH(k) (IN(k) && IN((k) + 1))
     const float* x = args.in[0]; const float* norm_gain = args.in[1];
     bf16* XB = (bf16*)(ws + WS_XB);
     float* rstd1 = (float*)(ws + WS_RSTD1); float* part2 = (float*)(ws + WS_PART2);
 
+_Pragma("unroll 1") for (int rep_ = 0; rep_ < NREP(0); ++rep_) {
     if (IN(0)) {
+        int tid0_ = F.wave * 64 + lane_id(); asm volatile("" : "+v"(tid0_)); F.tid = tid0_; F.lane = tid0_ & 63;
         LAS float* scr = (LAS float*)(F.lds + RING_OFF + F.wave * 16384);
         const int gw = F.vcu * NWAVES + F.wave, NGW = F.G * NWAVES;
         constexpr int I_AIN = (DM / 64) * (NA_IN / 32), I_O = (DM / 64) * (DM / 32), I_BIN = (DM / 64) * (NB_IN / 32);
@@ -583,42 +708,59 @@
         }
         if (BOTH(0)) xcd_barrier(bar);
     }
+}
+
     for (int hf = 0; hf < 2; ++hf) {
+_Pragma("unroll 1") for (int rep_ = 0; rep_ < NREP(1 + 2 * hf); ++rep_) {
         if (IN(1 + 2 * hf)) {
             pg8::Gemm g{XB + (size_t)hf * MHALF * DM, (const bf16*)(ws + WS_WAIN), MHALF, NA_IN, DM};
             pg8::StaticOrder S; S.init(MHALF, NA_IN, F.G, (int)blockIdx.x);
             pg8::EpiIn<0> E{(bf16*)(ws + WS_QKVA), SECA, (bf16*)(ws + WS_GATEA), rstd1, args.in[4], args.in[5], hf * MHALF, QSCALE};
-            pg8::gemm_phase<pg8::EpiIn<0>, pg8::StaticOrder, true>(F.lds + RING_OFF, g, S, E);
+            pg8::gemm_phase<pg8::EpiIn<0>, pg8::StaticOrder, true>(F.lds + RING_OFF, g, S, E, F.wave);
             if (BOTH(1 + 2 * hf)) xcd_barrier(bar);
         }
+}
+
+_Pragma("unroll 1") for (int rep_ = 0; rep_ < NREP(2 + 2 * hf); ++rep_) {
         if (IN(2 + 2 * hf)) {
             att::attn_a_phase(F, (const bf16*)(ws + WS_QKVA), (const bf16*)(ws + WS_GATEA), XB + (size_t)hf * MHALF * DM, args.in[6], args.in[4], args.in[5]);
             if (BOTH(2 + 2 * hf)) xcd_barrier(bar);
         }
-    }
+}
+
+    }
+_Pragma("unroll 1") for (int rep_ = 0; rep_ < NREP(5); ++rep_) {
     if (IN(5)) {
         pg8::Gemm g{XB, (const bf16*)(ws + WS_WAOUT), MTOK, DM, DM};
         pg8::StaticOrder S; S.init(MTOK, DM, F.G, (int)blockIdx.x);
         pg8::EpiOut E{x, args.out, (bf16*)(ws + WS_X1B), part2};
-        pg8::gemm_phase<pg8::EpiOut, pg8::StaticOrder, true>(F.lds + RING_OFF, g, S, E);
+        pg8::gemm_phase<pg8::EpiOut, pg8::StaticOrder, true>(F.lds + RING_OFF, g, S, E, F.wave);
         if (BOTH(5)) xcd_barrier(bar);
     }
+}
+
+_Pragma("unroll 1") for (int rep_ = 0; rep_ < NREP(6); ++rep_) {
     if (IN(6)) {
         pg8::Gemm g{(const bf16*)(ws + WS_X1B), (const bf16*)(ws + WS_WBIN), MTOK, NB_IN, DM};
         pg8::StaticOrder S; S.init(MTOK, NB_IN, F.G, (int)blockIdx.x);
         pg8::EpiIn<1> E{(bf16*)(ws + WS_QKVB), SECB, (bf16*)(ws + WS_GATEB), part2, args.in[9], args.in[10], 0, QSCALE};
-        pg8::gemm_phase<pg8::EpiIn<1>, pg8::StaticOrder, true>(F.lds + RING_OFF, g, S, E);
+        pg8::gemm_phase<pg8::EpiIn<1>, pg8::StaticOrder, true>(F.lds + RING_OFF, g, S, E, F.wave);
         if (BOTH(6)) xcd_barrier(bar);
     }
+}
+
+_Pragma("unroll 1") for (int rep_ = 0; rep_ < NREP(7); ++rep_) {
     if (IN(7)) {
         att::attn_b_phase(F, (const bf16*)(ws + WS_QKVB), (const bf16*)(ws + WS_GATEB), XB, args.in[11], args.in[9], args.in[10]);
         if (BOTH(7)) xcd_barrier(bar);
     }
+}
+
     if (IN(8)) {
         pg8::Gemm g{XB, (const bf16*)(ws + WS_WBOUT), MTOK, DM, DM};
         pg8::StaticOrder S; S.init(MTOK, DM, F.G, (int)blockIdx.x);
         pg8::EpiOut E{args.out, args.out, nullptr, nullptr};
-        pg8::gemm_phase<pg8::EpiOut, pg8::StaticOrder, true>(F.lds + RING_OFF, g, S, E);
+        pg8::gemm_phase<pg8::EpiOut, pg8::StaticOrder, true>(F.lds + RING_OFF, g, S, E, F.wave);
     }
 #undef IN
 #undef BOTH
```

After: 1.513 ms. 8.3% less time.
